# Kernel optimization log

Measured on AMD Instinct MI355X. Metric: run time of the kernel, lower is better.

## Reference

```python
"""Hybrid decoder trunk: DEPTH post-norm (DeepNorm) layers, each with Hymba-style
parallel head groups (multi-scale retention group + DSA-style indexer-selected
sparse attention group) sharing one combined input projection and one output
projection, followed by a dense SwiGLU FFN.

Inputs : x (BATCH, SEQ, D_MODEL) float32, positions (BATCH, SEQ) int32,
         per-layer parameters stacked on a leading DEPTH axis.
Output : (BATCH, SEQ, D_MODEL) float32.
"""
import jax, jax.numpy as jnp
from jax import lax
import numpy as np

D_MODEL = 1024
BATCH = 16
SEQ = 2048
DEPTH = 2

RET_HEADS = 4
RET_HEAD_DIM = 128
ATT_HEADS = 4
ATT_HEAD_DIM = 128
IDX_HEADS = 8
IDX_DIM = 64
RET_WIDTH = RET_HEADS * RET_HEAD_DIM
ATT_WIDTH = ATT_HEADS * ATT_HEAD_DIM
MIX_WIDTH = RET_WIDTH + ATT_WIDTH
FFN_HIDDEN = -(-(8 * D_MODEL) // (3 * 256)) * 256
TOPK_MAX = 256
ROPE_THETA = 10000.0
RET_CHUNK = 128
IDX_BLOCK = 128
ATT_BLOCK = 32
LN_EPS = 1e-5
DEEPNORM_ALPHA = (2.0 * DEPTH) ** 0.25
DEEPNORM_BETA = (8.0 * DEPTH) ** -0.25

IN_SIZES = (RET_WIDTH, RET_WIDTH, RET_WIDTH, RET_WIDTH,
            ATT_WIDTH, ATT_WIDTH, ATT_WIDTH,
            IDX_HEADS * IDX_DIM, IDX_DIM, IDX_HEADS)
IN_COLS = sum(IN_SIZES)
IN_SPLITS = tuple(int(s) for s in np.cumsum(IN_SIZES)[:-1])


def rope(x, positions):
    """Rotary embedding over the full head dim. x (B,S,H,d), positions (B,S)."""
    d = x.shape[-1]
    inv_freq = ROPE_THETA ** (-jnp.arange(0, d, 2, dtype=jnp.float32) / d)
    ang = positions.astype(jnp.float32)[..., None] * inv_freq
    cos = jnp.cos(ang)[:, :, None, :].astype(x.dtype)
    sin = jnp.sin(ang)[:, :, None, :].astype(x.dtype)
    x1, x2 = x[..., : d // 2], x[..., d // 2:]
    return jnp.concatenate([x1 * cos - x2 * sin, x1 * sin + x2 * cos], axis=-1)


def layer_norm(x, g, b):
    xf = x.astype(jnp.float32)
    mu = jnp.mean(xf, axis=-1, keepdims=True)
    var = jnp.mean(jnp.square(xf - mu), axis=-1, keepdims=True)
    y = (xf - mu) * lax.rsqrt(var + LN_EPS)
    return (y * g.astype(jnp.float32) + b.astype(jnp.float32)).astype(x.dtype)


def retention_chunkwise(q, k, v):
    """Causal multi-scale retention, chunkwise-recurrent form.
    q,k,v (B,S,H,d) -> (B,S,H,d). Per-head decay gamma_h = 1 - 2^(-5-h)."""
    B, S, H, d = q.shape
    C = RET_CHUNK
    N = S // C
    log_g = jnp.log(1.0 - 2.0 ** (-5.0 - jnp.arange(H, dtype=jnp.float32)))
    pos = jnp.arange(C, dtype=jnp.float32)
    rel = pos[:, None] - pos[None, :]
    decay_intra = jnp.where(rel >= 0,
                            jnp.exp(log_g[:, None, None] * jnp.maximum(rel, 0.0)),
                            0.0)
    decay_q = jnp.exp(log_g[:, None] * (pos + 1.0))
    decay_k = jnp.exp(log_g[:, None] * (C - 1.0 - pos))
    decay_chunk = jnp.exp(log_g * C)

    def to_chunks(t):
        return t.astype(jnp.float32).reshape(B, N, C, H, d).transpose(1, 0, 3, 2, 4)

    qc, kc, vc = to_chunks(q), to_chunks(k) * (d ** -0.5), to_chunks(v)
    scores = jnp.einsum('nbhid,nbhjd->nbhij', qc, kc) * decay_intra
    inner = jnp.einsum('nbhij,nbhjd->nbhid', scores, vc)
    kv = jnp.einsum('nbhjd,nbhje->nbhde', kc * decay_k[:, :, None], vc)

    def step(state, kv_n):
        return decay_chunk[:, None, None] * state + kv_n, state

    _, prev = lax.scan(step, jnp.zeros((B, H, d, d), jnp.float32), kv)
    cross = jnp.einsum('nbhid,nbhde->nbhie', qc, prev) * decay_q[:, :, None]
    out = inner + cross
    return out.transpose(1, 0, 3, 2, 4).reshape(B, S, H, d)


def indexer_topk(q_idx, k_idx, w_idx, topk):
    """Lightning indexer: I[t,s] = sum_h w[t,h] relu(q_idx[t,h].k_idx[s]), causal,
    top-k admissible keys per query. q_idx (B,S,HI,DI), k_idx (B,S,DI),
    w_idx (B,S,HI) -> selected key indices (B,S,topk) int32."""
    B, S, HI, DI = q_idx.shape
    nblk = S // IDX_BLOCK
    qf = q_idx.astype(jnp.float32) * (DI ** -0.5)
    kf = k_idx.astype(jnp.float32)
    wf = w_idx.astype(jnp.float32) * (HI ** -0.5)
    key_pos = jnp.arange(S)
    q_blocks = qf.reshape(B, nblk, IDX_BLOCK, HI, DI).swapaxes(0, 1)
    w_blocks = wf.reshape(B, nblk, IDX_BLOCK, HI).swapaxes(0, 1)
    q_pos = jnp.arange(S).reshape(nblk, IDX_BLOCK)

    def block(args):
        qb, wb, pb = args
        logits = jax.nn.relu(jnp.einsum('bqhd,bsd->bqhs', qb, kf))
        score = jnp.einsum('bqh,bqhs->bqs', wb, logits)
        score = jnp.where(key_pos[None, None, :] <= pb[None, :, None], score, -jnp.inf)
        _, sel = lax.top_k(score, topk)
        return sel.astype(jnp.int32)

    sel = lax.map(block, (q_blocks, w_blocks, q_pos))
    return sel.swapaxes(0, 1).reshape(B, S, topk)


def sparse_attention(q, k, v, sel):
    """Softmax attention over gathered selected keys. q,k,v (B,S,H,dh),
    sel (B,S,K) -> (B,S,H,dh). Selected indices beyond the query are masked."""
    B, S, H, dh = q.shape
    K = sel.shape[-1]
    nblk = S // ATT_BLOCK
    q_blocks = q.reshape(B, nblk, ATT_BLOCK, H, dh).swapaxes(0, 1)
    s_blocks = sel.reshape(B, nblk, ATT_BLOCK, K).swapaxes(0, 1)
    q_pos = jnp.arange(S).reshape(nblk, ATT_BLOCK)
    gather = jax.vmap(lambda t, i: t[i])

    def block(args):
        qb, sb, pb = args
        kb = gather(k, sb)
        vb = gather(v, sb)
        s = jnp.einsum('bqhd,bqkhd->bhqk', qb, kb).astype(jnp.float32) * (dh ** -0.5)
        valid = sb <= pb[None, :, None]
        s = jnp.where(valid[:, None, :, :], s, -jnp.inf)
        p = jax.nn.softmax(s, axis=-1).astype(vb.dtype)
        return jnp.einsum('bhqk,bqkhd->bqhd', p, vb)

    out = lax.map(block, (q_blocks, s_blocks, q_pos))
    return out.swapaxes(0, 1).reshape(B, S, H, dh)


def hybrid_layer(x, positions, w_in, ret_gn_gain, w_out, ln_mix_gain, ln_mix_bias,
                 w_gate_up, w_down, ln_ffn_gain, ln_ffn_bias):
    B, S, _ = x.shape
    topk = min(TOPK_MAX, S // 4)
    proj = x @ w_in
    rq, rk, rv, rg, aq, ak, av, iq, ik, iw = jnp.split(proj, IN_SPLITS, axis=-1)

    rq = rope(rq.reshape(B, S, RET_HEADS, RET_HEAD_DIM), positions)
    rk = rope(rk.reshape(B, S, RET_HEADS, RET_HEAD_DIM), positions)
    rv = rv.reshape(B, S, RET_HEADS, RET_HEAD_DIM)
    ret = retention_chunkwise(rq, rk, rv)
    mu = jnp.mean(ret, axis=-1, keepdims=True)
    var = jnp.mean(jnp.square(ret - mu), axis=-1, keepdims=True)
    ret = ((ret - mu) * lax.rsqrt(var + LN_EPS)).reshape(B, S, RET_WIDTH)
    ret = (ret * ret_gn_gain.astype(jnp.float32)).astype(x.dtype)
    ret = jax.nn.silu(rg) * ret

    aq = rope(aq.reshape(B, S, ATT_HEADS, ATT_HEAD_DIM), positions)
    ak = rope(ak.reshape(B, S, ATT_HEADS, ATT_HEAD_DIM), positions)
    av = av.reshape(B, S, ATT_HEADS, ATT_HEAD_DIM)
    iq = rope(iq.reshape(B, S, IDX_HEADS, IDX_DIM), positions)
    ik = rope(ik[:, :, None, :], positions)[:, :, 0, :]
    sel = indexer_topk(iq, ik, iw, topk)
    att = sparse_attention(aq, ak, av, sel).reshape(B, S, ATT_WIDTH)

    mix = jnp.concatenate([ret, att], axis=-1) @ w_out
    x = layer_norm(DEEPNORM_ALPHA * x + mix, ln_mix_gain, ln_mix_bias)

    gate, up = jnp.split(x @ w_gate_up, 2, axis=-1)
    ffn = (jax.nn.silu(gate) * up) @ w_down
    return layer_norm(DEEPNORM_ALPHA * x + ffn, ln_ffn_gain, ln_ffn_bias)


def setup_inputs(seed: int = 0) -> dict:
    key = jax.random.key(seed)
    ks = jax.random.split(key, 12)
    f32 = jnp.float32
    x = jax.random.normal(ks[0], (BATCH, SEQ, D_MODEL), f32)
    start = jax.random.randint(ks[1], (BATCH, 1), 0, 4096, dtype=jnp.int32)
    positions = (start + jnp.arange(SEQ, dtype=jnp.int32)[None, :]).astype(jnp.int32)
    w_in = jax.random.normal(ks[2], (DEPTH, D_MODEL, IN_COLS), f32) * D_MODEL ** -0.5
    ret_gn_gain = 1.0 + 0.02 * jax.random.normal(ks[3], (DEPTH, RET_WIDTH), f32)
    w_out = jax.random.normal(ks[4], (DEPTH, MIX_WIDTH, D_MODEL), f32) * (MIX_WIDTH ** -0.5 * DEEPNORM_BETA)
    ln_mix_gain = 1.0 + 0.02 * jax.random.normal(ks[5], (DEPTH, D_MODEL), f32)
    ln_mix_bias = 0.02 * jax.random.normal(ks[6], (DEPTH, D_MODEL), f32)
    w_gate_up = jax.random.normal(ks[7], (DEPTH, D_MODEL, 2 * FFN_HIDDEN), f32) * D_MODEL ** -0.5
    w_down = jax.random.normal(ks[8], (DEPTH, FFN_HIDDEN, D_MODEL), f32) * (FFN_HIDDEN ** -0.5 * DEEPNORM_BETA)
    ln_ffn_gain = 1.0 + 0.02 * jax.random.normal(ks[9], (DEPTH, D_MODEL), f32)
    ln_ffn_bias = 0.02 * jax.random.normal(ks[10], (DEPTH, D_MODEL), f32)
    return {"x": x, "positions": positions, "w_in": w_in, "ret_gn_gain": ret_gn_gain,
            "w_out": w_out, "ln_mix_gain": ln_mix_gain, "ln_mix_bias": ln_mix_bias,
            "w_gate_up": w_gate_up, "w_down": w_down,
            "ln_ffn_gain": ln_ffn_gain, "ln_ffn_bias": ln_ffn_bias}


def reference(x, positions, w_in, ret_gn_gain, w_out, ln_mix_gain, ln_mix_bias,
              w_gate_up, w_down, ln_ffn_gain, ln_ffn_bias):
    for layer in range(DEPTH):
        x = hybrid_layer(x, positions, w_in[layer], ret_gn_gain[layer], w_out[layer],
                         ln_mix_gain[layer], ln_mix_bias[layer], w_gate_up[layer],
                         w_down[layer], ln_ffn_gain[layer], ln_ffn_bias[layer])
    return x
```

## Files before the change

kernel.hip:

```cpp
#include <hip/hip_runtime.h>
#include <hip/hip_cooperative_groups.h>
#include <cstdio>
#include <cstdint>
namespace cg = cooperative_groups;
__device__ __forceinline__ int opaque_tid() { int t = threadIdx.x; asm volatile("" : "+v"(t)); return t; }

namespace pg8 {
#define PG8_LAS __attribute__((address_space(3)))
typedef unsigned short bf16_t;
typedef short bf16x8 __attribute__((ext_vector_type(8)));
typedef float f32x4 __attribute__((ext_vector_type(4)));
typedef unsigned u32x4 __attribute__((ext_vector_type(4)));
constexpr int BM = 256, BK = 64, HALF = 128, HTB = HALF * BK * 2  , STAGE_BYTES = 8 * HTB, NXCD = 8, WGM = 8;

__host__ __device__ __forceinline__ int lds_byte(int r, int c) { const int st = (r >> 4) * 2 + (c >> 5), rr = r & 15, cc = c & 31, ob = rr * 64 + cc * 2; return st * 1024 + (ob ^ (((ob >> 9) & 1) << 5)); }
__host__ __device__ __forceinline__ void stage_rc(int b, int& R, int& C) { const int st = b / 1024, sb = b % 1024, swz = sb ^ (((sb >> 9) & 1) << 5); R = (st >> 1) * 16 + swz / 64; C = (st & 1) * 32 + (swz % 64) / 2; }
__host__ __device__ __forceinline__ int perm32(int rho) { const int n = rho >> 4, i = rho & 15; return 8 * (i >> 2) + 4 * n + (i & 3); }

struct Unit { int pm, pn; };
struct Gemm { const bf16_t* A; const bf16_t* Bt; int M, N, K; };

struct StaticOrder {
    int nM, nN, nwg, G, c;
    __host__ __device__ void init(int M, int N, int G_, int c_) { nM = M / BM; nN = N / BM; nwg = nM * nN; G = G_; c = c_; }
    __host__ __device__ bool next(int i, Unit& u) const {
        const long L = (long)i * G + c; if (L >= nwg) return false;
        int wgid = (int)L; { const int q = nwg / NXCD, r = nwg % NXCD, xcd = wgid % NXCD, off = wgid / NXCD; wgid = (xcd < r ? xcd * (q + 1) : r * (q + 1) + (xcd - r) * q) + off; }
        const int nig = WGM * nN, gid = wgid / nig, fm = gid * WGM, gsz = (nM - fm) < WGM ? (nM - fm) : WGM;
        u.pm = fm + ((wgid % nig) % gsz); u.pn = (wgid % nig) / gsz; return true;
    }
    __device__ __forceinline__ void a_ready(const Unit&) const {}
    __device__ __forceinline__ void done(const Unit&) const {}
};

__device__ __forceinline__ unsigned cvt_pk_bf16(float lo, float hi) { unsigned r; asm volatile("v_cvt_pk_bf16_f32 %0, %1, %2" : "=v"(r) : "v"(lo), "v"(hi)); return r; }
typedef float f32x2 __attribute__((ext_vector_type(2)));

typedef unsigned u32x2 __attribute__((ext_vector_type(2)));
__device__ __forceinline__ float silu_f(float x) { return x * __builtin_amdgcn_rcpf(1.0f + __builtin_amdgcn_exp2f(-1.4426950408889634f * x)); }

struct EpiProj {
    static constexpr bool PERM = false, AFTER_DRAIN = false;
    unsigned char* D; const float* r128; const float* r64;
    static constexpr size_t MB = 1u << 20, O_RQ = 0, O_RK = 32 * MB, O_RV = 64 * MB, O_RG = 96 * MB, O_AQ = 128 * MB, O_AK = 160 * MB, O_AV = 192 * MB, O_IQ = 224 * MB, O_IK = 256 * MB, O_IW = 260 * MB;
    __device__ __forceinline__ void operator()(const f32x4 (&acc)[2][2][4][2], const Unit& u, int wr, int wc, int fr, int fq) const {
        const int pn = u.pn; const int rowb = u.pm * BM + wr * 64 + fr;
        if (pn < 4 || (pn >= 8 && pn < 12)) {
            const bool isatt = pn >= 8, isk = (pn & 2) != 0; const float sc = (!isatt && isk) ? 0.08838834764831845f : 1.0f;
            const int i0 = 16 * wc + 4 * fq;
#pragma unroll
            for (int ai = 0; ai < 2; ++ai)
#pragma unroll
                for (int m = 0; m < 4; ++m) {
                    const int row = rowb + ai * HALF + m * 16;
                    const f32x4 cs0 = *(const f32x4*)(r128 + ((size_t)row * 64 + i0) * 2), cs1 = *(const f32x4*)(r128 + ((size_t)row * 64 + i0) * 2 + 4);
                    const float c[4] = {cs0[0], cs0[2], cs1[0], cs1[2]}, s[4] = {cs0[1], cs0[3], cs1[1], cs1[3]};
#pragma unroll
                    for (int bj = 0; bj < 2; ++bj) {
                        const f32x4 x1 = acc[ai][bj][m][0], x2 = acc[ai][bj][m][1]; float o1[4], o2[4];
#pragma unroll
                        for (int j = 0; j < 4; ++j) { o1[j] = (x1[j] * c[j] - x2[j] * s[j]) * sc; o2[j] = (x1[j] * s[j] + x2[j] * c[j]) * sc; }
                        const int head = 2 * (pn & 1) + bj; bf16_t* dst;
                        if (!isatt) dst = (bf16_t*)(D + (isk ? O_RK : O_RQ)) + (size_t)row * 512 + head * 128;
                        else dst = (bf16_t*)(D + (isk ? O_AK : O_AQ)) + ((size_t)((row >> 11) * 4 + head) * 2048 + (row & 2047)) * 128;
                        u32x2 w1, w2; w1.x = cvt_pk_bf16(o1[0], o1[1]); w1.y = cvt_pk_bf16(o1[2], o1[3]); w2.x = cvt_pk_bf16(o2[0], o2[1]); w2.y = cvt_pk_bf16(o2[2], o2[3]);
                        *(u32x2*)(dst + i0) = w1; *(u32x2*)(dst + 64 + i0) = w2;
                    }
                }
        } else if (pn < 14) {
            const bool isg = (pn == 6 || pn == 7), isav = pn >= 12;
            bf16_t* base = (bf16_t*)(D + (isav ? O_AV : (isg ? O_RG : O_RV)));
#pragma unroll
            for (int ai = 0; ai < 2; ++ai)
#pragma unroll
                for (int m = 0; m < 4; ++m) {
                    const int row = rowb + ai * HALF + m * 16;
#pragma unroll
                    for (int bj = 0; bj < 2; ++bj) {
                        f32x4 v0 = acc[ai][bj][m][0], v1 = acc[ai][bj][m][1];
                        if (isg) {
#pragma unroll
                            for (int j = 0; j < 4; ++j) { v0[j] = silu_f(v0[j]); v1[j] = silu_f(v1[j]); }
                        }
                        const int col = (pn & 1) * 256 + bj * HALF + wc * 32 + 8 * fq;
                        bf16_t* dst = isav ? base + ((size_t)((row >> 11) * 4 + (col >> 7)) * 2048 + (row & 2047)) * 128 + (col & 127) : base + (size_t)row * 512 + col;
                        u32x4 w; w.x = cvt_pk_bf16(v0[0], v0[1]); w.y = cvt_pk_bf16(v0[2], v0[3]); w.z = cvt_pk_bf16(v1[0], v1[1]); w.w = cvt_pk_bf16(v1[2], v1[3]);
                        *(u32x4*)dst = w;
                    }
                }
        } else {
            const int i0 = 16 * (wc & 1) + 4 * fq;
#pragma unroll
            for (int ai = 0; ai < 2; ++ai)
#pragma unroll
                for (int m = 0; m < 4; ++m) {
                    const int row = rowb + ai * HALF + m * 16;
                    if (pn < 16 || wc < 2) {
                        const f32x4 cs0 = *(const f32x4*)(r64 + ((size_t)row * 32 + i0) * 2), cs1 = *(const f32x4*)(r64 + ((size_t)row * 32 + i0) * 2 + 4);
                        const float c[4] = {cs0[0], cs0[2], cs1[0], cs1[2]}, s[4] = {cs0[1], cs0[3], cs1[1], cs1[3]};
#pragma unroll
                        for (int bj = 0; bj < 2; ++bj) {
                            if (pn == 16 && bj == 1) continue;
                            const f32x4 x1 = acc[ai][bj][m][0], x2 = acc[ai][bj][m][1]; float o1[4], o2[4];
                            const float sc = pn < 16 ? 0.125f : 1.0f;
#pragma unroll
                            for (int j = 0; j < 4; ++j) { o1[j] = (x1[j] * c[j] - x2[j] * s[j]) * sc; o2[j] = (x1[j] * s[j] + x2[j] * c[j]) * sc; }
                            bf16_t* dst = pn < 16 ? (bf16_t*)(D + O_IQ) + (size_t)row * 512 + (4 * (pn - 14) + 2 * bj + (wc >> 1)) * 64 : (bf16_t*)(D + O_IK) + (size_t)row * 64;
                            u32x2 w1, w2; w1.x = cvt_pk_bf16(o1[0], o1[1]); w1.y = cvt_pk_bf16(o1[2], o1[3]); w2.x = cvt_pk_bf16(o2[0], o2[1]); w2.y = cvt_pk_bf16(o2[2], o2[3]);
                            *(u32x2*)(dst + i0) = w1; *(u32x2*)(dst + 32 + i0) = w2;
                        }
                    } else if (wc == 2 && fq < 2) {
                        *(f32x4*)((float*)(D + O_IW) + (size_t)row * 8 + 4 * fq) = acc[ai][0][m][0] * 0.35355339059327373f;
                    }
                }
        }
    }
};
struct EpiRes {
    static constexpr bool PERM = false, AFTER_DRAIN = false;
    const float* base; float* out; float alpha;
    __device__ __forceinline__ void operator()(const f32x4 (&acc)[2][2][4][2], const Unit& u, int wr, int wc, int fr, int fq) const {
        const int rowb = u.pm * BM + wr * 64 + fr, colb = u.pn * BM + wc * 32 + 4 * fq;
#pragma unroll
        for (int ai = 0; ai < 2; ++ai)
#pragma unroll
            for (int m = 0; m < 4; ++m) { const size_t off = (size_t)(rowb + ai * HALF + m * 16) * 1024 + colb;
#pragma unroll
                for (int bj = 0; bj < 2; ++bj)
#pragma unroll
                    for (int n = 0; n < 2; ++n) { const f32x4 b = *(const f32x4*)(base + off + bj * HALF + n * 16); *(f32x4*)(out + off + bj * HALF + n * 16) = b * alpha + acc[ai][bj][m][n]; } }
    }
};
struct EpiSwiGLU {
    static constexpr bool PERM = false, AFTER_DRAIN = false;
    bf16_t* h;
    __device__ __forceinline__ void operator()(const f32x4 (&acc)[2][2][4][2], const Unit& u, int wr, int wc, int fr, int fq) const {
        const int rowb = u.pm * BM + wr * 64 + fr, colb = u.pn * 128 + wc * 32 + 8 * fq;
#pragma unroll
        for (int ai = 0; ai < 2; ++ai)
#pragma unroll
            for (int m = 0; m < 4; ++m) {
                const f32x4 g0 = acc[ai][0][m][0], g1 = acc[ai][0][m][1], u0 = acc[ai][1][m][0], u1 = acc[ai][1][m][1]; float o[8];
#pragma unroll
                for (int j = 0; j < 4; ++j) { o[j] = silu_f(g0[j]) * u0[j]; o[4 + j] = silu_f(g1[j]) * u1[j]; }
                u32x4 w; w.x = cvt_pk_bf16(o[0], o[1]); w.y = cvt_pk_bf16(o[2], o[3]); w.z = cvt_pk_bf16(o[4], o[5]); w.w = cvt_pk_bf16(o[6], o[7]);
                *(u32x4*)(h + (size_t)(rowb + ai * HALF + m * 16) * 2816 + colb) = w;
            }
    }
};
template <class Epi, class Sched, bool ALIGN_EPI = false, bool SP2 = false>
__device__ __forceinline__ void gemm_phase(PG8_LAS unsigned char* lds, const Gemm g, const Sched& S, const Epi& E) {
    const int tid = opaque_tid(), wid = __builtin_amdgcn_readfirstlane(tid >> 6), lane = tid & 63, wr = wid >> 2, wc = wid & 3, fr = lane & 15, fq = lane >> 4;
    const int K = g.K, nt = K / BK;
    unsigned voffA[2], voffB[2];
#pragma unroll
    for (int i = 0; i < 2; ++i) { int R, C; stage_rc(tid * 16 + i * 8192, R, C); const int Rb = Epi::PERM ? ((R & ~31) + perm32(R & 31)) : R;
        voffA[i] = (unsigned)(R * K + C) * 2u; voffB[i] = (unsigned)(Rb * K + C) * 2u; }
    const size_t kstep = (size_t)(BK * 2);
    const size_t hstep = (size_t)HALF * K * 2;
    const size_t tstep = 2 * hstep;
    const unsigned ldsw = (unsigned)wid * 1024u;
    const int aoff = lds_byte(wr * 64 + fr, fq * 8), boff = lds_byte(wc * 32 + fr, fq * 8);
#define PG8_SA(b, h) (((b) * 2 + (h)) * HTB)
#define PG8_SB(b, h) ((4 + (b) * 2 + (h)) * HTB)
#define PG8_STAGE(bufoff, gbase, voff) do { _Pragma("unroll") for (int _i = 0; _i < 2; ++_i) \
        __builtin_amdgcn_global_load_lds((const unsigned*)((const char*)(gbase) + (voff)[_i]), (PG8_LAS unsigned*)(lds + (bufoff) + ldsw + _i * 8192), 16, 0, 0); } while (0)
#define PG8_LDA(dst, b, h) do { _Pragma("unroll") for (int m = 0; m < 4; ++m) _Pragma("unroll") for (int k = 0; k < 2; ++k) dst[m][k] = *(const PG8_LAS bf16x8*)(lds + PG8_SA(b, h) + aoff + m * 2048 + k * 1024); } while (0)
#define PG8_LDB(dst, b, h) do { _Pragma("unroll") for (int n = 0; n < 2; ++n) _Pragma("unroll") for (int k = 0; k < 2; ++k) dst[n][k] = *(const PG8_LAS bf16x8*)(lds + PG8_SB(b, h) + boff + n * 2048 + k * 1024); } while (0)
#define PG8_MMA(ai, bj, At, Bt) do { __builtin_amdgcn_s_setprio(1); _Pragma("unroll") for (int m = 0; m < 4; ++m) _Pragma("unroll") for (int n = 0; n < 2; ++n) _Pragma("unroll") for (int k = 0; k < 2; ++k) \
        acc[ai][bj][m][n] = __builtin_amdgcn_mfma_f32_16x16x32_bf16(Bt[n][k], At[m][k], acc[ai][bj][m][n], 0, 0, 0); __builtin_amdgcn_s_setprio(0); } while (0)
#define PG8_WAIT_V(n) asm volatile("s_waitcnt vmcnt(" #n ")" ::: "memory")
#define PG8_WAIT_L(n) asm volatile("s_waitcnt lgkmcnt(" #n ")" ::: "memory")
#define PG8_BAR __builtin_amdgcn_s_barrier()
#define PG8_SCHED __builtin_amdgcn_sched_barrier(0)
    Unit cur, nxt; int ui = 0;
    if (!S.next(0, cur)) return;
    f32x4 acc[2][2][4][2];
#pragma unroll
    for (int a = 0; a < 2; ++a)
#pragma unroll
        for (int b = 0; b < 2; ++b)
#pragma unroll
            for (int m = 0; m < 4; ++m)
#pragma unroll
                for (int n = 0; n < 2; ++n) acc[a][b][m][n] = (f32x4){0.f, 0.f, 0.f, 0.f};
    bf16x8 At[4][2], B0[2][2], B1[2][2];
    const char* cA = (const char*)g.A + (size_t)cur.pm * tstep; const char* cB = (const char*)g.Bt + (size_t)cur.pn * tstep;
    S.a_ready(cur);
    if constexpr (SP2) {
        PG8_STAGE(PG8_SB(0, 0), cB, voffB); PG8_STAGE(PG8_SB(0, 1), cB + hstep, voffB); PG8_STAGE(PG8_SA(0, 0), cA, voffA); PG8_STAGE(PG8_SA(0, 1), cA + hstep, voffA);
        if (wr == 1) PG8_BAR;
        PG8_WAIT_V(2); PG8_BAR;
        PG8_STAGE(PG8_SB(1, 0), cB + kstep, voffB); PG8_STAGE(PG8_SA(1, 0), cA + kstep, voffA); PG8_STAGE(PG8_SB(1, 1), cB + hstep + kstep, voffB);
        PG8_WAIT_V(6); PG8_BAR;
    } else {
        PG8_STAGE(PG8_SB(0, 0), cB, voffB); PG8_STAGE(PG8_SA(0, 0), cA, voffA); PG8_STAGE(PG8_SB(0, 1), cB + hstep, voffB); PG8_STAGE(PG8_SA(0, 1), cA + hstep, voffA);
        if (wr == 1) PG8_BAR;
        PG8_WAIT_V(4); PG8_BAR;
        PG8_STAGE(PG8_SB(1, 0), cB + kstep, voffB); PG8_STAGE(PG8_SA(1, 0), cA + kstep, voffA); PG8_STAGE(PG8_SB(1, 1), cB + hstep + kstep, voffB);
        PG8_WAIT_V(6); PG8_BAR;
    }
    for (;;) {
        const bool has_next = S.next(ui + 1, nxt);
        const char* nA = has_next ? (const char*)g.A + (size_t)nxt.pm * tstep : cA; const char* nB = has_next ? (const char*)g.Bt + (size_t)nxt.pn * tstep : cB;
        for (int t = 0; t < nt; t += 2) {
            const bool last = (t == nt - 2);
            const char* a1 = cA + (size_t)(t + 1) * kstep;
            const char* a2 = last ? nA : cA + (size_t)(t + 2) * kstep; const char* b2 = last ? nB : cB + (size_t)(t + 2) * kstep;
            const char* a3 = a2 + kstep; const char* b3 = b2 + kstep;
            if (last && has_next) S.a_ready(nxt);
            if constexpr (SP2) {
            PG8_LDB(B0, 0, 0); PG8_LDB(B1, 0, 1); PG8_SCHED; PG8_LDA(At, 0, 0); PG8_STAGE(PG8_SA(1, 1), a1 + hstep, voffA);
            PG8_WAIT_V(8); PG8_WAIT_L(0); PG8_BAR; PG8_MMA(0, 0, At, B0); PG8_MMA(0, 1, At, B1); PG8_BAR; PG8_SCHED;
            PG8_LDA(At, 0, 1); PG8_STAGE(PG8_SB(0, 0), b2, voffB); PG8_STAGE(PG8_SB(0, 1), b2 + hstep, voffB); PG8_STAGE(PG8_SA(0, 0), a2, voffA);
            PG8_WAIT_V(8); PG8_WAIT_L(0); PG8_BAR; PG8_MMA(1, 0, At, B0); PG8_MMA(1, 1, At, B1); PG8_BAR; PG8_SCHED;
            PG8_LDB(B0, 1, 0); PG8_LDB(B1, 1, 1); PG8_SCHED; PG8_LDA(At, 1, 0); PG8_STAGE(PG8_SA(0, 1), a2 + hstep, voffA);
            PG8_WAIT_V(8); PG8_WAIT_L(0); PG8_BAR; PG8_MMA(0, 0, At, B0); PG8_MMA(0, 1, At, B1); PG8_BAR; PG8_SCHED;
            PG8_LDA(At, 1, 1); PG8_STAGE(PG8_SB(1, 0), b3, voffB); PG8_STAGE(PG8_SB(1, 1), b3 + hstep, voffB); PG8_STAGE(PG8_SA(1, 0), a3, voffA);
            PG8_WAIT_V(8); PG8_WAIT_L(0); PG8_BAR; PG8_MMA(1, 0, At, B0); PG8_MMA(1, 1, At, B1); PG8_BAR; PG8_SCHED;
            } else {
            PG8_LDB(B0, 0, 0); PG8_SCHED; PG8_LDA(At, 0, 0); PG8_STAGE(PG8_SA(1, 1), a1 + hstep, voffA);
            PG8_WAIT_L(8); PG8_BAR; PG8_WAIT_L(0); PG8_MMA(0, 0, At, B0); PG8_BAR; PG8_SCHED;
            PG8_LDB(B1, 0, 1); PG8_STAGE(PG8_SB(0, 0), b2, voffB);
            PG8_BAR; PG8_WAIT_L(0); PG8_MMA(0, 1, At, B1); PG8_BAR;
            PG8_LDA(At, 0, 1); PG8_STAGE(PG8_SA(0, 0), a2, voffA);
            PG8_BAR; PG8_WAIT_L(0); PG8_MMA(1, 0, At, B0); PG8_BAR; PG8_SCHED;
            PG8_STAGE(PG8_SB(0, 1), b2 + hstep, voffB);
            PG8_WAIT_V(6); PG8_BAR; PG8_MMA(1, 1, At, B1); PG8_BAR;
            PG8_LDB(B0, 1, 0); PG8_SCHED; PG8_LDA(At, 1, 0); PG8_STAGE(PG8_SA(0, 1), a2 + hstep, voffA);
            PG8_WAIT_L(8); PG8_BAR; PG8_WAIT_L(0); PG8_MMA(0, 0, At, B0); PG8_BAR; PG8_SCHED;
            PG8_LDB(B1, 1, 1); PG8_STAGE(PG8_SB(1, 0), b3, voffB);
            PG8_BAR; PG8_WAIT_L(0); PG8_MMA(0, 1, At, B1); PG8_BAR;
            PG8_LDA(At, 1, 1); PG8_STAGE(PG8_SA(1, 0), a3, voffA);
            PG8_BAR; PG8_WAIT_L(0); PG8_MMA(1, 0, At, B0); PG8_BAR; PG8_SCHED;
            PG8_STAGE(PG8_SB(1, 1), b3 + hstep, voffB);
            PG8_WAIT_V(6); PG8_BAR; PG8_MMA(1, 1, At, B1); PG8_BAR;
            }
        }
        if constexpr (ALIGN_EPI) { if (wr == 0) PG8_BAR; }
        if constexpr (!Epi::AFTER_DRAIN) { E(acc, cur, wr, wc, fr, fq); S.done(cur); }
        if (!has_next) break;
#pragma unroll
        for (int a = 0; a < 2; ++a)
#pragma unroll
            for (int b = 0; b < 2; ++b)
#pragma unroll
                for (int m = 0; m < 4; ++m)
#pragma unroll
                    for (int n = 0; n < 2; ++n) acc[a][b][m][n] = (f32x4){0.f, 0.f, 0.f, 0.f};
        cur = nxt; cA = nA; cB = nB; ++ui;
        if constexpr (ALIGN_EPI) { if (wr == 1) PG8_BAR; }
    }
    PG8_WAIT_V(0);
    if constexpr (!ALIGN_EPI) { if (wr == 0) PG8_BAR; }
    PG8_BAR;
    if constexpr (Epi::AFTER_DRAIN) { E.fused(acc, cur, wr, wc, fr, fq, lds, wid, lane); S.done(cur); }
#undef PG8_SA
#undef PG8_SB
#undef PG8_STAGE
#undef PG8_LDA
#undef PG8_LDB
#undef PG8_MMA
#undef PG8_WAIT_V
#undef PG8_WAIT_L
#undef PG8_BAR
#undef PG8_SCHED
}
}

#define GAS __attribute__((address_space(1)))
#define LAS __attribute__((address_space(3)))
typedef unsigned short bf16;
typedef unsigned v4u __attribute__((ext_vector_type(4)));
typedef unsigned v2u __attribute__((ext_vector_type(2)));
typedef float f32x4 __attribute__((ext_vector_type(4)));
typedef float f32x16 __attribute__((ext_vector_type(16)));
typedef short bf16x8 __attribute__((ext_vector_type(8)));
typedef unsigned long long u64;

constexpr int BATCH = 16, SEQ = 2048, DM = 1024, DEPTH = 2, M = BATCH * SEQ;
constexpr int IN_COLS = 4168, IN_POS = 4352, FFN = 2816, TOPK = 256;
constexpr float LN_EPS = 1e-5f;
constexpr float DN_ALPHA = 1.4142135623730951f;
constexpr size_t MiB = 1u << 20;
constexpr size_t WS_CTL = 0, CTL_BYTES = 1 * MiB;
constexpr size_t WS_WIN = 1 * MiB, WS_WOUT = 10 * MiB, WS_WGU = 12 * MiB, WS_WDN = 23 * MiB;
constexpr size_t WS_R128 = 29 * MiB, WS_R64 = 45 * MiB;
constexpr size_t WS_B = 53 * MiB;
constexpr size_t WS_C = 117 * MiB;
constexpr size_t WS_D = 245 * MiB;
constexpr size_t D_RQ = 0, D_RK = 32 * MiB, D_RV = 64 * MiB, D_RG = 96 * MiB, D_AQ = 128 * MiB, D_AK = 160 * MiB, D_AV = 192 * MiB, D_IQ = 224 * MiB, D_IK = 256 * MiB, D_IW = 260 * MiB;
constexpr size_t D_H = 0, D_X1B = 176 * MiB;
constexpr size_t WS_END = 506 * MiB;
constexpr size_t O_KV = 0, O_MASK = 64 * MiB;

struct Args { const void* in[11]; float* out; unsigned char* ws; int layer, ph_lo, ph_hi, pad; };

__device__ __forceinline__ unsigned f2bf(float f) { unsigned u = __builtin_bit_cast(unsigned, f); return (u + 0x7fffu + ((u >> 16) & 1u)) >> 16; }
__device__ __forceinline__ unsigned pk2(float lo, float hi) { return f2bf(lo) | (f2bf(hi) << 16); }
__device__ __forceinline__ float bf2f(unsigned short b) { return __builtin_bit_cast(float, (unsigned)b << 16); }
__device__ __forceinline__ float wave_sum(float v) {
#pragma unroll
    for (int o = 1; o < 64; o <<= 1) v += __shfl_xor(v, o);
    return v;
}

__device__ __forceinline__ int map_in(int p) {
    const int pn = p >> 8, q = p & 255;
    if (pn < 4 || (pn >= 8 && pn < 12)) { const int blk = q >> 7, q7 = q & 127, wc = q7 >> 5, n = (q7 >> 4) & 1, r = q7 & 15; return pn * 256 + blk * 128 + 64 * n + 16 * wc + r; }
    if (pn < 14) { const int g = q >> 5, q5 = q & 31, n = q5 >> 4, fq = (q5 >> 2) & 3, j = q5 & 3; return pn * 256 + g * 32 + 8 * fq + 4 * n + j; }
    if (pn < 16 || q < 64) { const int B = q >> 6, q6 = q & 63, w = q6 >> 5, n = (q6 >> 4) & 1, r = q6 & 15; return pn * 256 + B * 64 + 32 * n + 16 * w + r; }
    if (q < 72) return 4096 + q;
    return -1;
}
__device__ __forceinline__ int map_gu(int p) { const int pn = p >> 8, q = p & 255, bj = q >> 7, q7 = q & 127, wc = q7 >> 5, n = (q7 >> 4) & 1, fq = (q7 >> 2) & 3, j = q7 & 3; return bj * FFN + pn * 128 + 32 * wc + 8 * fq + 4 * n + j; }
template <int MAP> __device__ __forceinline__ void transpose_item(const float* W, int K, int Nsrc, bf16* WT, LAS float* scr, int item, int nblk, int lane) {
    const int kb = item / nblk, nb = item % nblk, k0 = 64 * kb, n0 = 32 * nb;
    const int p = n0 + (lane & 31); const int sc = MAP == 0 ? p : (MAP == 1 ? map_in(p) : map_gu(p));
#pragma unroll 8
    for (int i = 0; i < 32; ++i) { const int kk = 2 * i + (lane >> 5); scr[kk * 33 + (lane & 31)] = sc >= 0 ? W[(size_t)(k0 + kk) * Nsrc + sc] : 0.f; }
    asm volatile("s_waitcnt lgkmcnt(0)" ::: "memory");
    const int c = lane & 7;
#pragma unroll
    for (int j = 0; j < 4; ++j) { const int n = (lane >> 3) + 8 * j; const LAS float* s = scr + (8 * c) * 33 + n;
        v4u o; o.x = pk2(s[0 * 33], s[1 * 33]); o.y = pk2(s[2 * 33], s[3 * 33]); o.z = pk2(s[4 * 33], s[5 * 33]); o.w = pk2(s[6 * 33], s[7 * 33]);
        *(v4u*)(WT + (size_t)(n0 + n) * K + k0 + 8 * c) = o; }
    asm volatile("s_waitcnt lgkmcnt(0)" ::: "memory");
}
__device__ __forceinline__ void convert_weights(const Args& a, int layer, int gw, int ngw, LAS float* scr, int lane) {
    const float* w_in = (const float*)a.in[2] + (size_t)layer * DM * IN_COLS; const float* w_out = (const float*)a.in[4] + (size_t)layer * DM * DM;
    const float* w_gu = (const float*)a.in[7] + (size_t)layer * DM * 2 * FFN; const float* w_dn = (const float*)a.in[8] + (size_t)layer * FFN * DM;
    bf16* WIN = (bf16*)(a.ws + WS_WIN); bf16* WOUT = (bf16*)(a.ws + WS_WOUT); bf16* WGU = (bf16*)(a.ws + WS_WGU); bf16* WDN = (bf16*)(a.ws + WS_WDN);
    constexpr int I_IN = (DM / 64) * (IN_POS / 32), I_OUT = (DM / 64) * (DM / 32), I_GU = (DM / 64) * (2 * FFN / 32), I_DN = (FFN / 64) * (DM / 32);
    for (int it = gw; it < I_IN + I_OUT + I_GU + I_DN; it += ngw) {
        int r = it;
        if (r < I_IN) { transpose_item<1>(w_in, DM, IN_COLS, WIN, scr, r, IN_POS / 32, lane); continue; } r -= I_IN;
        if (r < I_OUT) { transpose_item<0>(w_out, DM, DM, WOUT, scr, r, DM / 32, lane); continue; } r -= I_OUT;
        if (r < I_GU) { transpose_item<2>(w_gu, DM, 2 * FFN, WGU, scr, r, 2 * FFN / 32, lane); continue; } r -= I_GU;
        transpose_item<0>(w_dn, FFN, DM, WDN, scr, r, DM / 32, lane);
    }
}
__device__ __forceinline__ void convert_x_and_rope(const Args& a, int gt, int ngt) {
    const float* x = (const float*)a.in[0]; bf16* xb = (bf16*)(a.ws + WS_B);
    for (size_t i = gt; i < (size_t)M * DM / 8; i += ngt) { const f32x4 v0 = *(const f32x4*)(x + i * 8), v1 = *(const f32x4*)(x + i * 8 + 4);
        v4u o; o.x = pk2(v0[0], v0[1]); o.y = pk2(v0[2], v0[3]); o.z = pk2(v1[0], v1[1]); o.w = pk2(v1[2], v1[3]); *(v4u*)(xb + i * 8) = o; }
    const int* pos = (const int*)a.in[1]; float* r128 = (float*)(a.ws + WS_R128); float* r64 = (float*)(a.ws + WS_R64);
    for (int i = gt; i < M * 64; i += ngt) { const int row = i >> 6, f = i & 63;
        const float inv = (float)exp2(-(double)f * (13.287712379549449 / 64.0));
        const float ang = (float)pos[row] * inv;
        double rev = (double)ang * 0.15915494309189535; rev -= floor(rev); if (rev > 0.5) rev -= 1.0;
        const float r = (float)(rev * 6.283185307179586);
        const float c = cosf(r), s = sinf(r);
        r128[(size_t)i * 2] = c; r128[(size_t)i * 2 + 1] = s;
        if ((f & 1) == 0) { r64[((size_t)row * 32 + (f >> 1)) * 2] = c; r64[((size_t)row * 32 + (f >> 1)) * 2 + 1] = s; } }
}
__device__ __forceinline__ void ln_rows(const float* in, const float* g, const float* bta, float* outf, bf16* outb, int gw, int ngw, int lane) {
    f32x4 gv[4], bv[4];
#pragma unroll
    for (int j = 0; j < 4; ++j) { gv[j] = *(const f32x4*)(g + 4 * lane + 256 * j); bv[j] = *(const f32x4*)(bta + 4 * lane + 256 * j); }
    for (int m = gw; m < M; m += ngw) {
        const f32x4* xr = (const f32x4*)(in + (size_t)m * DM) + lane; f32x4 v[4]; float s = 0.f;
#pragma unroll
        for (int j = 0; j < 4; ++j) { v[j] = xr[64 * j]; s += (v[j][0] + v[j][1]) + (v[j][2] + v[j][3]); }
        const float mean = wave_sum(s) * (1.f / DM); float s2 = 0.f;
#pragma unroll
        for (int j = 0; j < 4; ++j) { v[j] = v[j] - mean; s2 += (v[j][0] * v[j][0] + v[j][1] * v[j][1]) + (v[j][2] * v[j][2] + v[j][3] * v[j][3]); }
        const float rstd = 1.f / sqrtf(wave_sum(s2) * (1.f / DM) + LN_EPS);
#pragma unroll
        for (int j = 0; j < 4; ++j) { const f32x4 y = v[j] * rstd * gv[j] + bv[j];
            *((f32x4*)(outf + (size_t)m * DM) + lane + 64 * j) = y;
            if (outb) { v2u o; o.x = pk2(y[0], y[1]); o.y = pk2(y[2], y[3]); *((v2u*)(outb + (size_t)m * DM) + lane + 64 * j) = o; } }
    }
}

__device__ __forceinline__ unsigned okey(float f) { const unsigned u = __builtin_bit_cast(unsigned, f); return (u & 0x80000000u) ? ~u : (u | 0x80000000u); }

constexpr int TS = 272;
constexpr int TILE_B = 128 * TS;
__device__ __forceinline__ int crow(int r, int hi) { return (r & 3) + 8 * (r >> 2) + 4 * hi; }
__device__ __forceinline__ void mm128(f32x16 (&acc)[2], const LAS unsigned char* A, const LAS unsigned char* Bt, int wr, int wc, int r32, int hi) {
    const LAS unsigned char* ap = A + (32 * wr + r32) * TS + hi * 16; const LAS unsigned char* bp = Bt + (64 * wc + r32) * TS + hi * 16;
#pragma unroll
    for (int s = 0; s < 8; ++s) {
        const bf16x8 av = *(const LAS bf16x8*)(ap + s * 32), b0 = *(const LAS bf16x8*)(bp + s * 32), b1 = *(const LAS bf16x8*)(bp + 32 * TS + s * 32);
        acc[0] = __builtin_amdgcn_mfma_f32_32x32x16_bf16(av, b0, acc[0], 0, 0, 0); acc[1] = __builtin_amdgcn_mfma_f32_32x32x16_bf16(av, b1, acc[1], 0, 0, 0);
    }
}
__device__ __forceinline__ void tile_load_nat(LAS unsigned char* T, const bf16* g, int ld, int tid) {
#pragma unroll
    for (int i = 0; i < 4; ++i) { const int row = (tid >> 4) + 32 * i, ch = tid & 15; *(LAS v4u*)(T + row * TS + ch * 16) = *(const v4u*)(g + (size_t)row * ld + ch * 8); }
}
template <bool SC> __device__ __forceinline__ void tile_load_tr(LAS unsigned char* T, const bf16* g, int ld, int tid, float sc) {
    const int j = tid & 127;
#pragma unroll
    for (int i = 0; i < 4; ++i) { const int c8 = (tid >> 7) + 4 * i; const v4u v = *(const v4u*)(g + (size_t)j * ld + c8 * 8);
#pragma unroll
        for (int q = 0; q < 8; ++q) { unsigned x = (v[q >> 1] >> ((q & 1) * 16)) & 0xffffu; if (SC) x = f2bf(bf2f((unsigned short)x) * sc);
            *(LAS unsigned short*)(T + (c8 * 8 + q) * TS + j * 2) = (unsigned short)x; } }
}
__device__ __forceinline__ void ret_kv_phase(LAS unsigned char* lds, const Args& a, int blk, int nblk) {
    const int tid = opaque_tid(), lane = tid & 63, wid = __builtin_amdgcn_readfirstlane(tid >> 6), r32 = lane & 31, hi = lane >> 5, wr = wid >> 1, wc = wid & 1;
    LAS unsigned char* Tv = lds; LAS unsigned char* Tk = lds + TILE_B;
    const bf16* rk = (const bf16*)(a.ws + WS_D + D_RK); const bf16* rv = (const bf16*)(a.ws + WS_D + D_RV); float* kvT = (float*)((unsigned char*)a.out + O_KV);
    for (int it = blk; it < 1024; it += nblk) {
        const int n = it & 15, h = (it >> 4) & 3, b = it >> 6;
        if (n == 15) continue;
        const float l2g = log2f(1.0f - exp2f(-5.0f - (float)h));
        const size_t row0 = (size_t)b * SEQ + n * 128;
        tile_load_tr<false>(Tv, rv + row0 * 512 + h * 128, 512, tid, 1.f);
        tile_load_tr<true>(Tk, rk + row0 * 512 + h * 128, 512, tid, exp2f((float)(127 - (tid & 127)) * l2g));
        __syncthreads();
        f32x16 acc[2]; acc[0] = f32x16{}; acc[1] = f32x16{};
        mm128(acc, Tv, Tk, wr, wc, r32, hi);
        float* o = kvT + (size_t)it * 16384;
#pragma unroll
        for (int ct = 0; ct < 2; ++ct)
#pragma unroll
            for (int r = 0; r < 16; ++r) o[(32 * wr + crow(r, hi)) * 128 + 64 * wc + 32 * ct + r32] = acc[ct][r];
        __syncthreads();
    }
}
__device__ __forceinline__ void ret_out_phase(LAS unsigned char* lds, const Args& a, int blk, int nblk) {
    const int tid = opaque_tid(), lane = tid & 63, wid = __builtin_amdgcn_readfirstlane(tid >> 6), r32 = lane & 31, hi = lane >> 5, wr = wid >> 1, wc = wid & 1;
    LAS unsigned char* Tq = lds; LAS unsigned char* Tk = lds + TILE_B; LAS unsigned char* Tv = lds + 2 * TILE_B; LAS unsigned char* Tst = lds + 3 * TILE_B;
    LAS float* Of = (LAS float*)lds;
    unsigned char* D = a.ws + WS_D; const bf16* rq = (const bf16*)(D + D_RQ); const bf16* rk = (const bf16*)(D + D_RK); const bf16* rv = (const bf16*)(D + D_RV); const bf16* rg = (const bf16*)(D + D_RG);
    const float* kvT = (const float*)((const unsigned char*)a.out + O_KV); bf16* mix = (bf16*)(a.ws + WS_B); const float* gain = (const float*)a.in[3] + a.layer * 512;
    for (int it = blk; it < 1024; it += nblk) {
        const int n = it & 15, h = (it >> 4) & 3, b = it >> 6;
        const float l2g = log2f(1.0f - exp2f(-5.0f - (float)h));
        const size_t row0 = (size_t)b * SEQ + n * 128;
        tile_load_nat(Tq, rq + row0 * 512 + h * 128, 512, tid);
        tile_load_nat(Tk, rk + row0 * 512 + h * 128, 512, tid);
        tile_load_tr<false>(Tv, rv + row0 * 512 + h * 128, 512, tid, 1.f);
        if (n > 0) {
            f32x4 s[8];
#pragma unroll
            for (int k = 0; k < 8; ++k) s[k] = (f32x4){0.f, 0.f, 0.f, 0.f};
            for (int m = 0; m < n; ++m) { const float w = exp2f((float)(128 * (n - 1 - m)) * l2g); const f32x4* src = (const f32x4*)(kvT + (size_t)((it & ~15) + m) * 16384) + tid;
#pragma unroll
                for (int k = 0; k < 8; ++k) s[k] += src[512 * k] * w; }
#pragma unroll
            for (int k = 0; k < 8; ++k) { const int idx = tid + 512 * k, e = idx >> 5, d4 = idx & 31; v2u o; o.x = pk2(s[k][0], s[k][1]); o.y = pk2(s[k][2], s[k][3]); *(LAS v2u*)(Tst + e * TS + d4 * 8) = o; }
        }
        __syncthreads();
        f32x16 acc[2]; acc[0] = f32x16{}; acc[1] = f32x16{};
        mm128(acc, Tq, Tk, wr, wc, r32, hi);
        __syncthreads();
#pragma unroll
        for (int ct = 0; ct < 2; ++ct)
#pragma unroll
            for (int r = 0; r < 16; ++r) { const int i = 32 * wr + crow(r, hi), j = 64 * wc + 32 * ct + r32;
                const float p = i >= j ? acc[ct][r] * exp2f((float)(i - j) * l2g) : 0.f;
                *(LAS unsigned short*)(Tk + i * TS + j * 2) = (unsigned short)f2bf(p); }
        __syncthreads();
        acc[0] = f32x16{}; acc[1] = f32x16{};
        if (n > 0) {
            mm128(acc, Tq, Tst, wr, wc, r32, hi);
#pragma unroll
            for (int r = 0; r < 16; ++r) { const float dq = exp2f((float)(32 * wr + crow(r, hi) + 1) * l2g); acc[0][r] *= dq; acc[1][r] *= dq; }
        }
        mm128(acc, Tk, Tv, wr, wc, r32, hi);
        __syncthreads();
#pragma unroll
        for (int ct = 0; ct < 2; ++ct)
#pragma unroll
            for (int r = 0; r < 16; ++r) Of[(32 * wr + crow(r, hi)) * 132 + 64 * wc + 32 * ct + r32] = acc[ct][r];
        __syncthreads();
        const float g0 = gain[h * 128 + 2 * lane], g1 = gain[h * 128 + 2 * lane + 1];
#pragma unroll 4
        for (int rr = 0; rr < 16; ++rr) { const int row = 16 * wid + rr;
            const float v0 = Of[row * 132 + 2 * lane], v1 = Of[row * 132 + 2 * lane + 1];
            const float mean = wave_sum(v0 + v1) * (1.f / 128.f); const float d0 = v0 - mean, d1 = v1 - mean;
            const float rs = 1.0f / sqrtf(wave_sum(d0 * d0 + d1 * d1) * (1.f / 128.f) + LN_EPS);
            const unsigned gg = *(const unsigned*)(rg + (row0 + row) * 512 + h * 128 + 2 * lane);
            *(unsigned*)(mix + (row0 + row) * 1024 + h * 128 + 2 * lane) = pk2(d0 * rs * g0 * bf2f((unsigned short)(gg & 0xffffu)), d1 * rs * g1 * bf2f((unsigned short)(gg >> 16))); }
        __syncthreads();
    }
}
constexpr int SROW = 2052;
__device__ __forceinline__ void idx_phase(LAS unsigned char* lds, const Args& a, int blk, int nblk) {
    const int tid = opaque_tid(), lane = tid & 63, wid = __builtin_amdgcn_readfirstlane(tid >> 6), c = lane & 15, g = lane >> 4;
    LAS float* Sc = (LAS float*)lds;
    unsigned char* D = a.ws + WS_D; const bf16* iq = (const bf16*)(D + D_IQ); const bf16* ik = (const bf16*)(D + D_IK); const float* iw = (const float*)(D + D_IW);
    u64* mask = (u64*)((unsigned char*)a.out + O_MASK);
    for (int it = blk; it < BATCH * 64; it += nblk) {
        const int b = it >> 6, qb = it & 63;
        for (int half = 0; half < 2; ++half) {
            const int q0 = qb * 32 + half * 16, ntile = q0 / 16 + 1;
            {
                const size_t rowq = (size_t)b * SEQ + q0 + c;
                bf16x8 qf[8][2];
#pragma unroll
                for (int h = 0; h < 8; ++h) { qf[h][0] = *(const bf16x8*)(iq + rowq * 512 + h * 64 + g * 8); qf[h][1] = *(const bf16x8*)(iq + rowq * 512 + h * 64 + 32 + g * 8); }
                const f32x4 w0 = *(const f32x4*)(iw + rowq * 8), w1 = *(const f32x4*)(iw + rowq * 8 + 4);
                const float wv[8] = {w0[0], w0[1], w0[2], w0[3], w1[0], w1[1], w1[2], w1[3]};
                for (int kt = wid; kt < ntile; kt += 8) {
                    const size_t krow = (size_t)b * SEQ + kt * 16 + c;
                    const bf16x8 kf0 = *(const bf16x8*)(ik + krow * 64 + g * 8), kf1 = *(const bf16x8*)(ik + krow * 64 + 32 + g * 8);
                    f32x4 sc = (f32x4){0.f, 0.f, 0.f, 0.f};
#pragma unroll
                    for (int h = 0; h < 8; ++h) { f32x4 ac = __builtin_amdgcn_mfma_f32_16x16x32_bf16(kf0, qf[h][0], (f32x4){0.f, 0.f, 0.f, 0.f}, 0, 0, 0);
                        ac = __builtin_amdgcn_mfma_f32_16x16x32_bf16(kf1, qf[h][1], ac, 0, 0, 0);
#pragma unroll
                        for (int r = 0; r < 4; ++r) sc[r] = fmaf(wv[h], fmaxf(ac[r], 0.f), sc[r]); }
#pragma unroll
                    for (int r = 0; r < 4; ++r) sc[r] += 0.0f;
                    *(LAS f32x4*)(Sc + c * SROW + kt * 16 + 4 * g) = sc;
                }
            }
            __syncthreads();
            for (int u = 0; u < 2; ++u) {
                const int cq = 2 * wid + u, t = q0 + cq;
                unsigned key[32];
#pragma unroll
                for (int i = 0; i < 32; ++i) { const int idx = 64 * i + lane; key[i] = 0u; if (idx <= t) key[i] = okey(Sc[cq * SROW + idx]); }
                u64 myw = 0ull;
                if (t < TOPK) {
#pragma unroll
                    for (int i = 0; i < 32; ++i) { const u64 w = __ballot(64 * i + lane <= t); if (lane == i) myw = w; }
                } else {
                    const int imax = t / 64 + 1;
                    unsigned thr = 0u;
                    for (int bit = 31; bit >= 0; --bit) { const unsigned cand = thr | (1u << bit); int cnt = 0;
#pragma unroll
                        for (int gq = 0; gq < 4; ++gq) if (imax > 8 * gq) {
#pragma unroll
                            for (int i = 8 * gq; i < 8 * gq + 8; ++i) cnt += __popcll(__ballot(key[i] >= cand)); }
                        if (cnt >= TOPK) thr = cand; }
                    int cgt = 0;
#pragma unroll
                    for (int i = 0; i < 32; ++i) cgt += __popcll(__ballot(key[i] > thr));
                    const int need = TOPK - cgt; int eqc = 0;
#pragma unroll
                    for (int i = 0; i < 32; ++i) { const bool eq = key[i] == thr; const u64 em = __ballot(eq);
                        const int rank = eqc + (int)__builtin_amdgcn_mbcnt_hi((unsigned)(em >> 32), __builtin_amdgcn_mbcnt_lo((unsigned)em, 0u));
                        const u64 w = __ballot(key[i] > thr || (eq && rank < need)); eqc += __popcll(em); if (lane == i) myw = w; }
                }
                if (lane < 32) mask[((size_t)b * 32 + lane) * SEQ + t] = myw;
            }
            __syncthreads();
        }
    }
}

namespace att {
constexpr int D = 128, NW = 8, QBLK = 32, KVBLK = 64, QB = NW * QBLK, LDO = 1024;
constexpr int SHM_V = KVBLK * D * 2, SHM_K = KVBLK * D * 2;
constexpr int LDS_BYTES = 2 * SHM_V + 2 * SHM_K + NW * 64 * 4;
constexpr float SCALE = 0.08838834764831845f, THR = 8.f;
typedef short s16x4 __attribute__((ext_vector_type(4)));
#define KSWZ(row, colB) ((row) * 256 + ((colB) ^ (((row) & 7) << 4)))
#define SBAR() __builtin_amdgcn_sched_barrier(0)
__device__ __forceinline__ int v_st(int k, int c) { const int kk = (k & ~0xC) | ((k & 4) << 1) | ((k & 8) >> 1); return ((kk >> 3) * 4 + (c >> 5)) * 512 + ((kk & 7) * 32 + (c & 31)) * 2; }
__device__ __forceinline__ int v_rd_base(int lane) { return ((lane & 3) << 3) | (((lane >> 2) & 3) << 6) | (((lane >> 4) & 1) << 5) | (((lane >> 5) & 1) << 8); }
constexpr int v_rd_off(int d0, int ks, int half) { return d0 * 512 + ks * 4096 + half * 2048; }
__device__ __forceinline__ unsigned cvtpk(float lo, float hi) { unsigned r; asm volatile("v_cvt_pk_bf16_f32 %0, %1, %2" : "=v"(r) : "v"(lo), "v"(hi)); return r; }
__device__ __forceinline__ bf16x8 load8(const bf16* p) { return *reinterpret_cast<const bf16x8*>(p); }
__device__ __forceinline__ void mask_bits(f32x16& p0, f32x16& p1, u64 mw, int hi) {
    const float NEG = -__builtin_inff();
    const unsigned lo = (unsigned)mw >> (4 * hi), h2 = (unsigned)(mw >> 32) >> (4 * hi);
#pragma unroll
    for (int r = 0; r < 16; ++r) { const int c = (r & 3) + 8 * (r >> 2);
        if (!((lo >> c) & 1u)) p0[r] = NEG;
        if (!((h2 >> c) & 1u)) p1[r] = NEG; }
}
__device__ __forceinline__ void partialSM(f32x16& p0, f32x16& p1, float& m_reg, float& mn, float& alpha) {
    float pmax = p0[0]; for (int r = 1; r < 16; ++r) pmax = fmaxf(pmax, p0[r]); for (int r = 0; r < 16; ++r) pmax = fmaxf(pmax, p1[r]);
    { auto rr = __builtin_amdgcn_permlane32_swap(__float_as_uint(pmax), __float_as_uint(pmax), false, false);
      pmax = fmaxf(__uint_as_float(rr[0]), __uint_as_float(rr[1])); }
    constexpr float C2 = 1.4426950408889634f * SCALE;
    if (__builtin_expect(__all((pmax - m_reg) * SCALE <= THR), 1)) { mn = m_reg; alpha = 1.f; }
    else { mn = fmaxf(m_reg, pmax); alpha = __builtin_amdgcn_exp2f((m_reg - mn) * C2); m_reg = mn; }
    const float mnL = -mn * C2;
    for (int r = 0; r < 16; ++r) p0[r] = fmaf(p0[r], C2, mnL); for (int r = 0; r < 16; ++r) p1[r] = fmaf(p1[r], C2, mnL);
    for (int r = 0; r < 16; ++r) p0[r] = __builtin_amdgcn_exp2f(p0[r]);
}
__device__ __forceinline__ void finishSM(f32x16& p0, f32x16& p1, float alpha, float& l_reg, bf16x8& pa0, bf16x8& pa1, bf16x8& pa2, bf16x8& pa3) {
    for (int r = 0; r < 16; ++r) p1[r] = __builtin_amdgcn_exp2f(p1[r]);
    float ps = 0; for (int r = 0; r < 16; ++r) ps += p0[r]; for (int r = 0; r < 16; ++r) ps += p1[r];
    { auto rr = __builtin_amdgcn_permlane32_swap(__float_as_uint(ps), __float_as_uint(ps), false, false);
      ps = __uint_as_float(rr[0]) + __uint_as_float(rr[1]); }
    l_reg = l_reg * alpha + ps;
#define PK4(P, B_, OUT) do { unsigned a0 = cvtpk(P[B_+0], P[B_+1]), a1 = cvtpk(P[B_+2], P[B_+3]);                          \
        unsigned b0 = cvtpk(P[B_+4], P[B_+5]), b1 = cvtpk(P[B_+6], P[B_+7]);                                             \
        auto r0 = __builtin_amdgcn_permlane32_swap(a0, b0, false, false); auto r1 = __builtin_amdgcn_permlane32_swap(a1, b1, false, false); \
        v4u w = {r0[0], r1[0], r0[1], r1[1]}; OUT = *reinterpret_cast<bf16x8*>(&w); } while (0)
    PK4(p0, 0, pa0); PK4(p0, 8, pa1); PK4(p1, 0, pa2); PK4(p1, 8, pa3);
#undef PK4
}
template <int KB>
__device__ __forceinline__ void qkt(f32x16& p0, f32x16& p1, const char* K_lds, int r32, int hi, const bf16x8* qr) {
    p0 = f32x16{}; p1 = f32x16{};
    const char* kb[4];
#pragma unroll
    for (int dd = 0; dd < 4; ++dd) kb[dd] = K_lds + KB * SHM_K + KSWZ(r32, (dd * 16 + hi * 8) * 2);
#pragma unroll
    for (int d0 = 0; d0 < 8; ++d0) { const char* a = kb[d0 & 3] + (d0 >> 2) * 128;
        bf16x8 b0 = *reinterpret_cast<const bf16x8*>(a);
        bf16x8 b1 = *reinterpret_cast<const bf16x8*>(a + 32 * 256);
        p0 = __builtin_amdgcn_mfma_f32_32x32x16_bf16(b0, qr[d0], p0, 0, 0, 0);
        p1 = __builtin_amdgcn_mfma_f32_32x32x16_bf16(b1, qr[d0], p1, 0, 0, 0); }
}
template <int VB>
__device__ __forceinline__ void pv_tile(f32x16* o, int vb0, bf16x8 pa0, bf16x8 pa1, bf16x8 pa2, bf16x8 pa3) {
#define TRRD(dst, off) asm volatile("ds_read_b64_tr_b16 %0, %1 offset:%2" : "=&v"(dst) : "v"(vb0), "i"(off) : "memory")
#define PV_D0(d0) do { s16x4 l0, l1, l2, l3, h0, h1, h2, h3; constexpr int b_ = VB * SHM_V + v_rd_off(d0, 0, 0); \
        TRRD(l0, b_); TRRD(h0, b_ + 2048); TRRD(l1, b_ + 4096); TRRD(h1, b_ + 6144); TRRD(l2, b_ + 8192); TRRD(h2, b_ + 10240); TRRD(l3, b_ + 12288); TRRD(h3, b_ + 14336); \
        asm volatile("s_waitcnt lgkmcnt(0)" ::: "memory"); SBAR(); \
        o[d0] = __builtin_amdgcn_mfma_f32_32x32x16_bf16(pa0, (bf16x8){l0[0], l0[1], l0[2], l0[3], h0[0], h0[1], h0[2], h0[3]}, o[d0], 0, 0, 0);   \
        o[d0] = __builtin_amdgcn_mfma_f32_32x32x16_bf16(pa1, (bf16x8){l1[0], l1[1], l1[2], l1[3], h1[0], h1[1], h1[2], h1[3]}, o[d0], 0, 0, 0);   \
        o[d0] = __builtin_amdgcn_mfma_f32_32x32x16_bf16(pa2, (bf16x8){l2[0], l2[1], l2[2], l2[3], h2[0], h2[1], h2[2], h2[3]}, o[d0], 0, 0, 0);   \
        o[d0] = __builtin_amdgcn_mfma_f32_32x32x16_bf16(pa3, (bf16x8){l3[0], l3[1], l3[2], l3[3], h3[0], h3[1], h3[2], h3[3]}, o[d0], 0, 0, 0); } while (0)
    PV_D0(0); PV_D0(1); PV_D0(2); PV_D0(3);
#undef PV_D0
#undef TRRD
}
struct BlockRef { const bf16* Q; const bf16* K; const bf16* V; bf16* O; const u64* Mk; int P0; };
struct Seam { bf16x8 qr[8]; bf16x8 st_v0, st_v1, st_k0, st_k1; };
#define ROW(p, k0, rr) ((p) + (size_t)((k0) + (rr)) * D + sc)
#define VMW() asm volatile("s_waitcnt vmcnt(0)" ::: "memory")
#define VMWN(n) asm volatile("s_waitcnt vmcnt(%0)" :: "i"(n) : "memory")
#define SLOAD_H(Kp, Vp, k0) do { S.st_v0 = load8(ROW(Vp, k0, sr)); S.st_v1 = load8(ROW(Vp, k0, 32 + sr)); S.st_k0 = load8(ROW(Kp, k0, sr)); S.st_k1 = load8(ROW(Kp, k0, 32 + sr)); } while (0)
#define SWRITE_HK(bf) do { *(bf16x8*)(K_lds + (bf) * SHM_K + kws) = S.st_k0; *(bf16x8*)(K_lds + (bf) * SHM_K + kws + 32 * 256) = S.st_k1; } while (0)
#define SWRITE_HV(bf) do { *(bf16x8*)(V_lds + (bf) * SHM_V + vst0) = S.st_v0; *(bf16x8*)(V_lds + (bf) * SHM_V + vst1) = S.st_v1; } while (0)
#define SWRITE_H(bf) do { SWRITE_HV(bf); SWRITE_HK(bf); } while (0)
__device__ __forceinline__ void prime(const BlockRef& cur, char* lds, Seam& S) {
    const int tid = opaque_tid(), wid = __builtin_amdgcn_readfirstlane(tid >> 6), lane = tid & 63, r32 = lane & 31, hi = lane >> 5;
    const int sr = tid >> 4, sc = (tid & 15) * 8, kws = KSWZ(sr, sc * 2); char* K_lds = lds + 2 * SHM_V;
    for (int d0 = 0; d0 < 8; ++d0) S.qr[d0] = load8(cur.Q + (size_t)(wid * QBLK + r32) * D + d0 * 16 + hi * 8);
    SLOAD_H(cur.K, cur.V, 0); VMW(); SWRITE_HK(0);
    __syncthreads();
}
__device__ __forceinline__ void block(const BlockRef& cur, const BlockRef& nxt, char* lds, Seam& S) {
    const int tid = opaque_tid(), wid = __builtin_amdgcn_readfirstlane(tid >> 6), lane = tid & 63, r32 = lane & 31, hi = lane >> 5;
    const int NT = (cur.P0 + QB) / KVBLK;
    char* V_lds = lds; char* K_lds = lds + 2 * SHM_V;
    float* ws = (float*)(lds + 2 * SHM_V + 2 * SHM_K) + wid * 64; float* li_l = ws, * al_l = ws + 32;
    float m_reg = -1e30f, l_reg = 0; f32x16 o[4] = {};
    const int sr = tid >> 4, sc = (tid & 15) * 8, vst0 = v_st(sr, sc), vst1 = v_st(32 + sr, sc), kws = KSWZ(sr, sc * 2);
    const int vb0 = (int)(uintptr_t)V_lds + v_rd_base(lane);
    const bf16* Kh = cur.K; const bf16* Vh = cur.V;
    const u64* mk = cur.Mk + wid * QBLK + r32;
#define RESC(a) do { if (__any((a) < 1.f)) { if (hi == 0) al_l[r32] = (a); asm volatile("s_waitcnt lgkmcnt(0)" ::: "memory");              \
                     for (int d_ = 0; d_ < 4; ++d_) for (int r = 0; r < 16; ++r) o[d_][r] *= al_l[crow(r, hi)]; } } while (0)
#define KBASE(t) ((t) * KVBLK)
#define SEAM_K0() do { VMWN(8); SWRITE_HK(0); SBAR(); } while (0)
    f32x16 pA0, pA1, pB0, pB1; float mnA, mnB, alA, alB; bf16x8 pa0, pa1, pa2, pa3; u64 mw;
    SWRITE_HV(0); SBAR();
    mw = mk[0];
    if (NT > 1) SLOAD_H(Kh, Vh, KBASE(1));
    SBAR(); qkt<0>(pA0, pA1, K_lds, r32, hi, S.qr);
    mask_bits(pA0, pA1, mw, hi); partialSM(pA0, pA1, m_reg, mnA, alA);
    if (NT > 1) { VMW(); SWRITE_H(1); }
    __syncthreads();
#define HALF_STEP(PX0, PX1, mnX, alX, PY0, PY1, alY, t, KB, VB, SB) do {                                                      \
        SBAR(); mw = mk[(size_t)(t) * SEQ]; qkt<KB>(PX0, PX1, K_lds, r32, hi, S.qr);                                          \
        finishSM(PY0, PY1, alY, l_reg, pa0, pa1, pa2, pa3); SBAR();                                                           \
        if ((t) + 1 < NT) { SLOAD_H(Kh, Vh, KBASE((t) + 1)); SBAR(); }                                                        \
        pv_tile<VB>(o, vb0, pa0, pa1, pa2, pa3); mask_bits(PX0, PX1, mw, hi); partialSM(PX0, PX1, m_reg, mnX, alX);         \
        __syncthreads();                                                                                                      \
        if ((t) + 1 < NT) { VMW(); SWRITE_H(SB); }                                                                            \
        RESC(alX); __syncthreads(); } while (0)
    for (int t = 1; t + 1 < NT; t += 2) {
        HALF_STEP(pB0, pB1, mnB, alB, pA0, pA1, alA, t, 1, 0, 0);
        HALF_STEP(pA0, pA1, mnA, alA, pB0, pB1, alB, t + 1, 0, 1, 1);
    }
    mw = mk[(size_t)(NT - 1) * SEQ];
    SBAR(); qkt<1>(pB0, pB1, K_lds, r32, hi, S.qr); SBAR();
    SLOAD_H(nxt.K, nxt.V, 0); SBAR();
#pragma unroll
    for (int d0 = 0; d0 < 8; ++d0) S.qr[d0] = load8(nxt.Q + (size_t)(wid * QBLK + r32) * D + d0 * 16 + hi * 8);
    SBAR();
    finishSM(pA0, pA1, alA, l_reg, pa0, pa1, pa2, pa3); SBAR();
    pv_tile<0>(o, vb0, pa0, pa1, pa2, pa3);
    mask_bits(pB0, pB1, mw, hi); partialSM(pB0, pB1, m_reg, mnB, alB); __syncthreads(); RESC(alB);
    finishSM(pB0, pB1, alB, l_reg, pa0, pa1, pa2, pa3); SBAR(); pv_tile<1>(o, vb0, pa0, pa1, pa2, pa3);
    SBAR(); SEAM_K0();
    if (hi == 0) li_l[r32] = l_reg; asm volatile("s_waitcnt lgkmcnt(0)" ::: "memory");
    float rli[16];
#pragma unroll
    for (int r = 0; r < 16; ++r) rli[r] = __builtin_amdgcn_rcpf(li_l[crow(r, hi)]);
    bf16* Ow = cur.O + (size_t)(wid * QBLK) * LDO;
#pragma unroll
    for (int r = 0; r < 16; ++r) { const int orow = crow(r, hi);
#pragma unroll
        for (int d0 = 0; d0 < 4; ++d0) { const float v = o[d0][r] * rli[r];
            const float vn = __shfl_xor(v, 1);
            if ((r32 & 1) == 0) *(unsigned*)(Ow + (size_t)orow * LDO + d0 * 32 + r32) = cvtpk(v, vn); } }
    __syncthreads();
#undef RESC
#undef KBASE
#undef SEAM_K0
#undef HALF_STEP
}
#undef ROW
#undef VMW
#undef VMWN
#undef SLOAD_H
#undef SWRITE_HK
#undef SWRITE_HV
#undef SWRITE_H
#undef KSWZ
#undef SBAR
__device__ __forceinline__ BlockRef make_ref(const Args& a, int bh, int qb) {
    unsigned char* Dp = a.ws + WS_D; BlockRef r; const int b = bh >> 2, h = bh & 3; const size_t hb = (size_t)bh * SEQ;
    r.Q = (const bf16*)(Dp + D_AQ) + (hb + (size_t)qb * QB) * D; r.K = (const bf16*)(Dp + D_AK) + hb * D; r.V = (const bf16*)(Dp + D_AV) + hb * D;
    r.O = (bf16*)(a.ws + WS_B) + ((size_t)b * SEQ + (size_t)qb * QB) * LDO + 512 + h * 128;
    r.Mk = (const u64*)((const unsigned char*)a.out + O_MASK) + (size_t)b * 32 * SEQ + qb * QB; r.P0 = qb * QB;
    return r;
}
__device__ __forceinline__ void phase(unsigned char* lds_generic, const Args& a, int blk, int nblk) {
    char* lds = (char*)lds_generic;
    constexpr int NITEM = BATCH * 4 * 4;
    int L = blk; if (L >= NITEM) return;
    int pass = 0; BlockRef cur = make_ref(a, L >> 2, L & 3);
    Seam S; prime(cur, lds, S);
    for (;;) {
        const bool more_pass = pass == 0, more_item = L + nblk < NITEM, last = !more_pass && !more_item;
        int Ln = L, passn = pass + 1; if (!more_pass) { passn = 0; Ln = more_item ? L + nblk : L; }
        const int x = Ln & 3; const BlockRef nxt = last ? cur : make_ref(a, Ln >> 2, passn ? 7 - x : x);
        block(cur, nxt, lds, S);
        if (last) break;
        cur = nxt; pass = passn; L = Ln;
    }
}
}
__global__ void __launch_bounds__(256) k_convert_w(Args a) {
    __shared__ float scr[4][64 * 33];
    const int lane = threadIdx.x & 63, wave = threadIdx.x >> 6;
    convert_weights(a, a.layer, blockIdx.x * 4 + wave, gridDim.x * 4, (LAS float*)scr[wave], lane);
}
__global__ void __launch_bounds__(256) k_convert_x(Args a) { convert_x_and_rope(a, blockIdx.x * 256 + threadIdx.x, gridDim.x * 256); }
__global__ void __launch_bounds__(256) k_ln(Args a) {
    const int lane = threadIdx.x & 63, gw = blockIdx.x * 4 + (threadIdx.x >> 6), ngw = gridDim.x * 4;
    if (a.ph_lo == 0) ln_rows(a.out, (const float*)a.in[5] + a.layer * DM, (const float*)a.in[6] + a.layer * DM, a.out, (bf16*)(a.ws + WS_D + D_X1B), gw, ngw, lane);
    else if (a.layer + 1 < DEPTH) ln_rows(a.out, (const float*)a.in[9] + a.layer * DM, (const float*)a.in[10] + a.layer * DM, (float*)(a.ws + WS_C), (bf16*)(a.ws + WS_B), gw, ngw, lane);
    else ln_rows(a.out, (const float*)a.in[9] + a.layer * DM, (const float*)a.in[10] + a.layer * DM, a.out, nullptr, gw, ngw, lane);
}
__global__ void __launch_bounds__(512, 2) k_gemm(Args a) {
    extern __shared__ __attribute__((aligned(16))) unsigned char lds[];
    PG8_LAS unsigned char* L = (PG8_LAS unsigned char*)lds;
    unsigned char* ws = a.ws; unsigned char* D = ws + WS_D;
    const float* xres = a.layer == 0 ? (const float*)a.in[0] : (const float*)(ws + WS_C);
    pg8::StaticOrder S;
    if (a.ph_lo == 1) {
        pg8::Gemm g{(const bf16*)(ws + WS_B), (const bf16*)(ws + WS_WIN), M, IN_POS, DM}; S.init(M, IN_POS, gridDim.x, blockIdx.x);
        pg8::EpiProj E{D, (const float*)(ws + WS_R128), (const float*)(ws + WS_R64)};
        static_assert(pg8::EpiProj::O_RK == D_RK && pg8::EpiProj::O_RV == D_RV && pg8::EpiProj::O_RG == D_RG && pg8::EpiProj::O_AQ == D_AQ && pg8::EpiProj::O_AK == D_AK && pg8::EpiProj::O_AV == D_AV && pg8::EpiProj::O_IQ == D_IQ && pg8::EpiProj::O_IK == D_IK && pg8::EpiProj::O_IW == D_IW, "projection map");
        pg8::gemm_phase<pg8::EpiProj, pg8::StaticOrder, true, true>(L, g, S, E);
    } else if (a.ph_lo == 2) {
        pg8::Gemm g{(const bf16*)(ws + WS_B), (const bf16*)(ws + WS_WOUT), M, DM, DM}; S.init(M, DM, gridDim.x, blockIdx.x);
        pg8::EpiRes E{xres, a.out, DN_ALPHA};
        pg8::gemm_phase<pg8::EpiRes, pg8::StaticOrder, true, true>(L, g, S, E);
    } else if (a.ph_lo == 3) {
        pg8::Gemm g{(const bf16*)(D + D_X1B), (const bf16*)(ws + WS_WGU), M, 2 * FFN, DM}; S.init(M, 2 * FFN, gridDim.x, blockIdx.x);
        pg8::EpiSwiGLU E{(bf16*)(D + D_H)};
        pg8::gemm_phase<pg8::EpiSwiGLU, pg8::StaticOrder, true, true>(L, g, S, E);
    } else {
        pg8::Gemm g{(const bf16*)(D + D_H), (const bf16*)(ws + WS_WDN), M, DM, FFN}; S.init(M, DM, gridDim.x, blockIdx.x);
        pg8::EpiRes E{a.out, a.out, DN_ALPHA};
        pg8::gemm_phase<pg8::EpiRes, pg8::StaticOrder, true, true>(L, g, S, E);
    }
}

#ifndef FAST_RET
#define FAST_RET 1
#endif
#ifndef FAST_IDX
#define FAST_IDX 1
#endif
#ifndef FAST_ATT
#define FAST_ATT 1
#endif
constexpr int LDS_BYTES = 147456;
__global__ void __launch_bounds__(512, 2) k_fast(Args a) {
    extern __shared__ __attribute__((aligned(16))) unsigned char lds[];
    LAS unsigned char* L = (LAS unsigned char*)lds;
    if (a.ph_lo == 20) ret_kv_phase(L, a, blockIdx.x, gridDim.x);
    else if (a.ph_lo == 21) idx_phase(L, a, blockIdx.x, gridDim.x);
    else if (a.ph_lo == 30) ret_out_phase(L, a, blockIdx.x, gridDim.x);
    else att::phase(lds, a, blockIdx.x, gridDim.x);
}
__device__ __forceinline__ float block_sum128(float v, float* red) {
    v = wave_sum(v); __syncthreads(); if ((threadIdx.x & 63) == 0) red[threadIdx.x >> 6] = v; __syncthreads(); return red[0] + red[1];
}
__global__ void __launch_bounds__(128) k_naive_ret(Args a) {
    __shared__ float sq[128], sk[128], red[2];
    unsigned char* D = a.ws + WS_D; const bf16* rq = (const bf16*)(D + D_RQ); const bf16* rk = (const bf16*)(D + D_RK); const bf16* rv = (const bf16*)(D + D_RV); const bf16* rg = (const bf16*)(D + D_RG);
    bf16* mix = (bf16*)(a.ws + WS_B); const float* gain = (const float*)a.in[3] + a.layer * 512;
    const int b = blockIdx.x >> 2, h = blockIdx.x & 3, e = threadIdx.x;
    const float gamma = 1.0f - exp2f(-5.0f - (float)h); const float gn = gain[h * 128 + e];
    float S[128];
#pragma unroll
    for (int d = 0; d < 128; ++d) S[d] = 0.f;
    for (int t = 0; t < SEQ; ++t) {
        const size_t row = (size_t)b * SEQ + t;
        sq[e] = bf2f(rq[row * 512 + h * 128 + e]); sk[e] = bf2f(rk[row * 512 + h * 128 + e]); const float v = bf2f(rv[row * 512 + h * 128 + e]);
        __syncthreads();
        float o = 0.f;
#pragma unroll
        for (int d = 0; d < 128; ++d) { S[d] = gamma * S[d] + sk[d] * v; o += sq[d] * S[d]; }
        const float mean = block_sum128(o, red) * (1.f / 128.f); const float dv = o - mean;
        const float var = block_sum128(dv * dv, red) * (1.f / 128.f);
        const float y = dv * (1.0f / sqrtf(var + LN_EPS)) * gn * bf2f(rg[row * 512 + h * 128 + e]);
        mix[row * 1024 + h * 128 + e] = (bf16)f2bf(y);
        __syncthreads();
    }
}
__global__ void __launch_bounds__(256) k_naive_idx(Args a) {
    __shared__ float sq[512]; __shared__ float sw[8]; __shared__ unsigned keys[SEQ]; __shared__ int cnt[4];
    unsigned char* D = a.ws + WS_D; const bf16* iq = (const bf16*)(D + D_IQ); const bf16* ik = (const bf16*)(D + D_IK); const float* iw = (const float*)(D + D_IW);
    u64* mask = (u64*)((unsigned char*)a.out + O_MASK);
    const int t = blockIdx.x, b = blockIdx.y, tid = threadIdx.x, lane = tid & 63, wave = tid >> 6; const size_t row = (size_t)b * SEQ + t;
    sq[tid] = bf2f(iq[row * 512 + tid]); sq[tid + 256] = bf2f(iq[row * 512 + 256 + tid]); if (tid < 8) sw[tid] = iw[row * 8 + tid];
    __syncthreads();
    unsigned key[8];
#pragma unroll
    for (int k = 0; k < 8; ++k) { const int s = tid + 256 * k; key[k] = 0u;
        if (s <= t) { float kf[64]; const bf16* kr = ik + ((size_t)b * SEQ + s) * 64;
#pragma unroll
            for (int d = 0; d < 64; ++d) kf[d] = bf2f(kr[d]);
            float sc = 0.f;
#pragma unroll
            for (int h = 0; h < 8; ++h) { float dot = 0.f;
#pragma unroll
                for (int d = 0; d < 64; ++d) dot += sq[h * 64 + d] * kf[d];
                sc += sw[h] * fmaxf(dot, 0.f); }
            key[k] = okey(sc + 0.0f); }
        keys[s] = key[k]; }
    __syncthreads();
    bool sel[8];
    if (t < TOPK) {
#pragma unroll
        for (int k = 0; k < 8; ++k) sel[k] = (tid + 256 * k) <= t;
    } else {
        unsigned thr = 0u;
        for (int bit = 31; bit >= 0; --bit) { const unsigned cand = thr | (1u << bit); int c = 0;
#pragma unroll
            for (int k = 0; k < 8; ++k) c += __popcll(__ballot(key[k] >= cand));
            __syncthreads(); if (lane == 0) cnt[wave] = c; __syncthreads();
            if (cnt[0] + cnt[1] + cnt[2] + cnt[3] >= TOPK) thr = cand; }
        int c = 0;
#pragma unroll
        for (int k = 0; k < 8; ++k) c += __popcll(__ballot(key[k] > thr));
        __syncthreads(); if (lane == 0) cnt[wave] = c; __syncthreads();
        const int need = TOPK - (cnt[0] + cnt[1] + cnt[2] + cnt[3]);
#pragma unroll
        for (int k = 0; k < 8; ++k) { const int s = tid + 256 * k; sel[k] = key[k] > thr;
            if (key[k] == thr) { int rank = 0; for (int s2 = 0; s2 < s; ++s2) rank += (keys[s2] == thr) ? 1 : 0; sel[k] = rank < need; } }
    }
#pragma unroll
    for (int k = 0; k < 8; ++k) { const u64 w = __ballot(sel[k]); if (lane == 0) mask[((size_t)b * 32 + 4 * k + wave) * SEQ + t] = w; }
}
__global__ void __launch_bounds__(256) k_naive_att(Args a) {
    __shared__ float sp[4][SEQ]; __shared__ float sqv[4][128];
    unsigned char* D = a.ws + WS_D; const bf16* aq = (const bf16*)(D + D_AQ); const bf16* ak = (const bf16*)(D + D_AK); const bf16* av = (const bf16*)(D + D_AV);
    const u64* mask = (const u64*)((const unsigned char*)a.out + O_MASK); bf16* mix = (bf16*)(a.ws + WS_B);
    const int t = blockIdx.x, b = blockIdx.y, lane = threadIdx.x & 63, h = threadIdx.x >> 6; const size_t hb = ((size_t)b * 4 + h) * SEQ;
    sqv[h][lane] = bf2f(aq[(hb + t) * 128 + lane]); sqv[h][lane + 64] = bf2f(aq[(hb + t) * 128 + 64 + lane]);
    __syncthreads();
    float mx = -INFINITY;
    for (int j = 0; j <= t / 64; ++j) { const u64 w = mask[((size_t)b * 32 + j) * SEQ + t]; const int s = 64 * j + lane; float sc = -INFINITY;
        if ((w >> lane) & 1ull) { const bf16* kr = ak + (hb + s) * 128; float dot = 0.f;
            for (int d = 0; d < 128; ++d) dot += sqv[h][d] * bf2f(kr[d]);
            sc = dot * 0.08838834764831845f; }
        sp[h][s] = sc; mx = fmaxf(mx, sc); }
#pragma unroll
    for (int o = 1; o < 64; o <<= 1) mx = fmaxf(mx, __shfl_xor(mx, o));
    __syncthreads();
    float l = 0.f, o0 = 0.f, o1 = 0.f;
    for (int s = 0; s < 64 * (t / 64 + 1); ++s) { const float sc = sp[h][s]; if (sc == -INFINITY) continue;
        const float p = __expf(sc - mx); l += p; const bf16* vr = av + (hb + s) * 128; o0 += p * bf2f(vr[lane]); o1 += p * bf2f(vr[64 + lane]); }
    const float il = 1.0f / l; const size_t row = (size_t)b * SEQ + t;
    mix[row * 1024 + 512 + h * 128 + lane] = (bf16)f2bf(o0 * il); mix[row * 1024 + 512 + h * 128 + 64 + lane] = (bf16)f2bf(o1 * il);
}


#ifndef MEGA
#define MEGA 1
#endif
__global__ void __launch_bounds__(512, 2) k_mega(Args a0) {
    extern __shared__ __attribute__((aligned(16))) unsigned char lds[];
    LAS unsigned char* L = (LAS unsigned char*)lds; PG8_LAS unsigned char* LG = (PG8_LAS unsigned char*)lds;
    cg::grid_group grid = cg::this_grid();
    const int blk = blockIdx.x, G = gridDim.x;
#define TIDS() const int tid = opaque_tid(), lane = tid & 63, wave = __builtin_amdgcn_readfirstlane(tid >> 6), gw = blk * 8 + wave, ngw = G * 8; (void)lane; (void)gw; (void)ngw
#define BAR() grid.sync()
    Args a = a0; a.layer = 0;
    unsigned char* ws = a.ws; unsigned char* D = ws + WS_D;
    { TIDS(); convert_weights(a, 0, gw, ngw, (LAS float*)(L + wave * 8448), lane); convert_x_and_rope(a, blk * 512 + tid, G * 512); }
    BAR();
    for (int layer = 0; layer < DEPTH; ++layer) {
        a.layer = layer;
        const float* xres = layer == 0 ? (const float*)a.in[0] : (const float*)(ws + WS_C);
        pg8::StaticOrder S;
        {
            pg8::Gemm g{(const bf16*)(ws + WS_B), (const bf16*)(ws + WS_WIN), M, IN_POS, DM}; S.init(M, IN_POS, G, blk);
            pg8::EpiProj E{D, (const float*)(ws + WS_R128), (const float*)(ws + WS_R64)};
            pg8::gemm_phase<pg8::EpiProj, pg8::StaticOrder, true, true>(LG, g, S, E);
        }
        BAR();
        ret_kv_phase(L, a, blk, G); idx_phase(L, a, blk, G);
        BAR();
        att::phase(lds, a, blk, G); ret_out_phase(L, a, blk, G);
        BAR();
        {
            pg8::Gemm g{(const bf16*)(ws + WS_B), (const bf16*)(ws + WS_WOUT), M, DM, DM}; S.init(M, DM, G, blk);
            pg8::EpiRes E{xres, a.out, DN_ALPHA};
            pg8::gemm_phase<pg8::EpiRes, pg8::StaticOrder, true, true>(LG, g, S, E);
        }
        BAR();
        { TIDS(); ln_rows(a.out, (const float*)a.in[5] + layer * DM, (const float*)a.in[6] + layer * DM, a.out, (bf16*)(D + D_X1B), gw, ngw, lane); }
        BAR();
        {
            pg8::Gemm g{(const bf16*)(D + D_X1B), (const bf16*)(ws + WS_WGU), M, 2 * FFN, DM}; S.init(M, 2 * FFN, G, blk);
            pg8::EpiSwiGLU E{(bf16*)(D + D_H)};
            pg8::gemm_phase<pg8::EpiSwiGLU, pg8::StaticOrder, true, true>(LG, g, S, E);
        }
        BAR();
        {
            pg8::Gemm g{(const bf16*)(D + D_H), (const bf16*)(ws + WS_WDN), M, DM, FFN}; S.init(M, DM, G, blk);
            pg8::EpiRes E{a.out, a.out, DN_ALPHA};
            pg8::gemm_phase<pg8::EpiRes, pg8::StaticOrder, true, true>(LG, g, S, E);
        }
        BAR();
        if (layer + 1 < DEPTH) {
            TIDS(); ln_rows(a.out, (const float*)a.in[9] + layer * DM, (const float*)a.in[10] + layer * DM, (float*)(ws + WS_C), (bf16*)(ws + WS_B), gw, ngw, lane);
            convert_weights(a, layer + 1, gw, ngw, (LAS float*)(L + wave * 8448), lane);
            BAR();
        } else {
            TIDS(); ln_rows(a.out, (const float*)a.in[9] + layer * DM, (const float*)a.in[10] + layer * DM, a.out, nullptr, gw, ngw, lane);
        }
    }
#undef BAR
}

extern "C" void kernel_launch(void* const* d_in, const int* in_sizes, int n_in, void* d_out, int out_size, void* d_ws, size_t ws_size, hipStream_t stream) {
    static int init = 0;
    if (!init) { init = 1;
        if (n_in != 11 || out_size != M * DM || ws_size < WS_END) fprintf(stderr, "kernel_launch: unexpected shapes: n_in %d out %d ws %zu (need >= %zu)\n", n_in, out_size, ws_size, (size_t)WS_END);
        (void)hipFuncSetAttribute((const void*)k_gemm, hipFuncAttributeMaxDynamicSharedMemorySize, 131072);
        (void)hipFuncSetAttribute((const void*)k_fast, hipFuncAttributeMaxDynamicSharedMemorySize, LDS_BYTES);
    }
    Args a{}; for (int i = 0; i < 11; ++i) a.in[i] = d_in[i]; a.out = (float*)d_out; a.ws = (unsigned char*)d_ws;
#if MEGA
    static int grid = 0;
    if (!grid) {
        int dev = 0, cus = 0, per_cu = 0; (void)hipGetDevice(&dev); (void)hipDeviceGetAttribute(&cus, hipDeviceAttributeMultiprocessorCount, dev);
        (void)hipFuncSetAttribute((const void*)k_mega, hipFuncAttributeMaxDynamicSharedMemorySize, LDS_BYTES);
        if (hipOccupancyMaxActiveBlocksPerMultiprocessor(&per_cu, (const void*)k_mega, 512, LDS_BYTES) != hipSuccess || per_cu < 1) { fprintf(stderr, "kernel_launch: occupancy query says %d blocks per CU\n", per_cu); per_cu = 1; }
        grid = cus * 1;
        if (grid <= 0) grid = 256;
    }
    { void* args[] = {&a}; const hipError_t e = hipLaunchCooperativeKernel((void*)k_mega, dim3(grid), dim3(512), args, LDS_BYTES, stream);
      if (e != hipSuccess) fprintf(stderr, "kernel_launch: cooperative launch failed: %s (grid %d)\n", hipGetErrorString(e), grid); }
    return;
#endif
    hipLaunchKernelGGL(k_convert_x, dim3(2048), dim3(256), 0, stream, a);
    for (int layer = 0; layer < DEPTH; ++layer) {
        a.layer = layer; a.ph_lo = 0; a.ph_hi = 0;
        hipLaunchKernelGGL(k_convert_w, dim3(1024), dim3(256), 0, stream, a);
        a.ph_lo = 1; hipLaunchKernelGGL(k_gemm, dim3(256), dim3(512), 131072, stream, a);
#if FAST_RET
        a.ph_lo = 20; hipLaunchKernelGGL(k_fast, dim3(256), dim3(512), LDS_BYTES, stream, a);
        a.ph_lo = 30; hipLaunchKernelGGL(k_fast, dim3(256), dim3(512), LDS_BYTES, stream, a);
#else
        hipLaunchKernelGGL(k_naive_ret, dim3(64), dim3(128), 0, stream, a);
#endif
#if FAST_IDX
        a.ph_lo = 21; hipLaunchKernelGGL(k_fast, dim3(256), dim3(512), LDS_BYTES, stream, a);
#else
        hipLaunchKernelGGL(k_naive_idx, dim3(SEQ, BATCH), dim3(256), 0, stream, a);
#endif
#if FAST_ATT
        a.ph_lo = 31; hipLaunchKernelGGL(k_fast, dim3(256), dim3(512), LDS_BYTES, stream, a);
#else
        hipLaunchKernelGGL(k_naive_att, dim3(SEQ, BATCH), dim3(256), 0, stream, a);
#endif
        a.ph_lo = 2; hipLaunchKernelGGL(k_gemm, dim3(256), dim3(512), 131072, stream, a);
        a.ph_lo = 0; hipLaunchKernelGGL(k_ln, dim3(2048), dim3(256), 0, stream, a);
        a.ph_lo = 3; hipLaunchKernelGGL(k_gemm, dim3(256), dim3(512), 131072, stream, a);
        a.ph_lo = 4; hipLaunchKernelGGL(k_gemm, dim3(256), dim3(512), 131072, stream, a);
        a.ph_lo = 1; hipLaunchKernelGGL(k_ln, dim3(2048), dim3(256), 0, stream, a);
    }
}
```

Before: 4.098 ms.

## Rewrite retention as recurrent bf16 state scan, restructure indexer, add XCD-hierarchical barrier

```diff
diff --git a/kernel.hip b/kernel.hip
--- a/kernel.hip
+++ b/kernel.hip
@@ -3,6 +3,7 @@
 #include <cstdio>
 #include <cstdint>
 namespace cg = cooperative_groups;
+template <class T> __device__ __forceinline__ T* opq(T* p) { asm volatile("" : "+s"(p)); return p; }
 __device__ __forceinline__ int opaque_tid() { int t = threadIdx.x; asm volatile("" : "+v"(t)); return t; }
 
 namespace pg8 {
@@ -294,6 +295,9 @@
 constexpr size_t WS_END = 506 * MiB;
 constexpr size_t O_KV = 0, O_MASK = 64 * MiB;
 
+#ifndef PROBE_DUP
+#define PROBE_DUP 0
+#endif
 struct Args { const void* in[11]; float* out; unsigned char* ws; int layer, ph_lo, ph_hi, pad; };
 
 __device__ __forceinline__ unsigned f2bf(float f) { unsigned u = __builtin_bit_cast(unsigned, f); return (u + 0x7fffu + ((u >> 16) & 1u)) >> 16; }
@@ -398,150 +402,264 @@
         for (int q = 0; q < 8; ++q) { unsigned x = (v[q >> 1] >> ((q & 1) * 16)) & 0xffffu; if (SC) x = f2bf(bf2f((unsigned short)x) * sc);
             *(LAS unsigned short*)(T + (c8 * 8 + q) * TS + j * 2) = (unsigned short)x; } }
 }
-__device__ __forceinline__ void ret_kv_phase(LAS unsigned char* lds, const Args& a, int blk, int nblk) {
-    const int tid = opaque_tid(), lane = tid & 63, wid = __builtin_amdgcn_readfirstlane(tid >> 6), r32 = lane & 31, hi = lane >> 5, wr = wid >> 1, wc = wid & 1;
-    LAS unsigned char* Tv = lds; LAS unsigned char* Tk = lds + TILE_B;
-    const bf16* rk = (const bf16*)(a.ws + WS_D + D_RK); const bf16* rv = (const bf16*)(a.ws + WS_D + D_RV); float* kvT = (float*)((unsigned char*)a.out + O_KV);
-    for (int it = blk; it < 1024; it += nblk) {
-        const int n = it & 15, h = (it >> 4) & 3, b = it >> 6;
-        if (n == 15) continue;
-        const float l2g = log2f(1.0f - exp2f(-5.0f - (float)h));
-        const size_t row0 = (size_t)b * SEQ + n * 128;
-        tile_load_tr<false>(Tv, rv + row0 * 512 + h * 128, 512, tid, 1.f);
-        tile_load_tr<true>(Tk, rk + row0 * 512 + h * 128, 512, tid, exp2f((float)(127 - (tid & 127)) * l2g));
+constexpr size_t O_ST = 72 * MiB;
+__device__ __forceinline__ unsigned cvtpk_c(float lo, float hi) { typedef float f2 __attribute__((ext_vector_type(2))); typedef __bf16 b2 __attribute__((ext_vector_type(2))); f2 v = {lo, hi}; b2 r = __builtin_convertvector(v, b2); return __builtin_bit_cast(unsigned, r); }
+typedef short s16x4 __attribute__((ext_vector_type(4)));
+__device__ __forceinline__ bf16x8 tr_pair(const LAS unsigned char* p, int off2) {
+    const s16x4 lo = __builtin_bit_cast(s16x4, __builtin_amdgcn_ds_read_tr16_b64_v4i16((LAS s16x4*)p)), hi = __builtin_bit_cast(s16x4, __builtin_amdgcn_ds_read_tr16_b64_v4i16((LAS s16x4*)(p + off2)));
+    return (bf16x8){lo[0], lo[1], lo[2], lo[3], hi[0], hi[1], hi[2], hi[3]};
+}
+constexpr int VS = 80;
+__device__ __forceinline__ void ret_state_phase(LAS unsigned char* lds, const Args& a, int blk, int nblk) {
+    const int tid = opaque_tid(), lane = tid & 63, wid = __builtin_amdgcn_readfirstlane(tid >> 6), c = lane & 15, g = lane >> 4, q = (lane >> 2) & 3, p = lane & 3;
+    LAS unsigned char* Tk = lds; LAS unsigned char* Tv = lds + TILE_B;
+    unsigned char* wsp = opq(a.ws); const GAS bf16* rk = (const GAS bf16*)(wsp + WS_D + D_RK); const GAS bf16* rv = (const GAS bf16*)(wsp + WS_D + D_RV);
+    GAS bf16* St = (GAS bf16*)((unsigned char*)opq(a.out) + O_ST);
+    for (int it = blk; it < 256; it += nblk) {
+        const int eb = it & 3, h = (it >> 2) & 3, b = it >> 4;
+        const float l2g = log2f(1.0f - exp2f(-5.0f - (float)h)), gC = exp2f(128.f * l2g);
+        float dec[4];
+#pragma unroll
+        for (int i = 0; i < 4; ++i) dec[i] = exp2f((float)(127 - ((tid >> 4) + 32 * i)) * l2g);
+        const GAS bf16* kbase = rk + ((size_t)b * SEQ) * 512 + h * 128 + (tid & 15) * 8; const GAS bf16* vbase = rv + ((size_t)b * SEQ + (tid >> 2)) * 512 + h * 128 + eb * 32 + (tid & 3) * 8;
+        v4u kr[4], vr;
+#define RS_LOAD(n_) do { _Pragma("unroll") for (int i = 0; i < 4; ++i) kr[i] = *(const GAS v4u*)(kbase + (size_t)((n_) * 128 + (tid >> 4) + 32 * i) * 512); vr = *(const GAS v4u*)(vbase + (size_t)(n_) * 128 * 512); } while (0)
+        RS_LOAD(0);
+        f32x4 st0 = (f32x4){0.f, 0.f, 0.f, 0.f}, st1 = st0;
+        const LAS unsigned char* ap = Tk + (8 * g + q) * TS + (16 * wid + 4 * p) * 2; const LAS unsigned char* bp = Tv + (8 * g + q) * VS + (4 * p) * 2;
+        for (int n = 0; n < 15; ++n) {
+            __syncthreads();
+#pragma unroll
+            for (int i = 0; i < 4; ++i) { v4u o;
+#pragma unroll
+                for (int w2 = 0; w2 < 4; ++w2) { const unsigned x = kr[i][w2]; o[w2] = cvtpk_c(__uint_as_float(x << 16) * dec[i], __uint_as_float(x & 0xffff0000u) * dec[i]); }
+                *(LAS v4u*)(Tk + ((tid >> 4) + 32 * i) * TS + (tid & 15) * 16) = o; }
+            *(LAS v4u*)(Tv + (tid >> 2) * VS + (tid & 3) * 16) = vr;
+            if (n + 1 < 15) RS_LOAD(n + 1);
+            __syncthreads();
+            f32x4 a0 = (f32x4){0.f, 0.f, 0.f, 0.f}, a1 = a0;
+#pragma unroll
+            for (int ks = 0; ks < 4; ++ks) { const bf16x8 af = tr_pair(ap + ks * 32 * TS, 4 * TS), b0 = tr_pair(bp + ks * 32 * VS, 4 * VS), b1 = tr_pair(bp + ks * 32 * VS + 32, 4 * VS);
+                a0 = __builtin_amdgcn_mfma_f32_16x16x32_bf16(af, b0, a0, 0, 0, 0); a1 = __builtin_amdgcn_mfma_f32_16x16x32_bf16(af, b1, a1, 0, 0, 0); }
+            st0 = st0 * gC + a0; st1 = st1 * gC + a1;
+            GAS bf16* so = St + ((size_t)(b * 4 + h) * 15 + n) * 16384 + (size_t)(eb * 32 + c) * 128 + 16 * wid + 4 * g;
+            v2u o0, o1; o0.x = cvtpk_c(st0[0], st0[1]); o0.y = cvtpk_c(st0[2], st0[3]); o1.x = cvtpk_c(st1[0], st1[1]); o1.y = cvtpk_c(st1[2], st1[3]);
+            *(GAS v2u*)so = o0; *(GAS v2u*)(so + 16 * 128) = o1;
+        }
+#undef RS_LOAD
         __syncthreads();
-        f32x16 acc[2]; acc[0] = f32x16{}; acc[1] = f32x16{};
-        mm128(acc, Tv, Tk, wr, wc, r32, hi);
-        float* o = kvT + (size_t)it * 16384;
-#pragma unroll
-        for (int ct = 0; ct < 2; ++ct)
-#pragma unroll
-            for (int r = 0; r < 16; ++r) o[(32 * wr + crow(r, hi)) * 128 + 64 * wc + 32 * ct + r32] = acc[ct][r];
-        __syncthreads();
-    }
-}
-__device__ __forceinline__ void ret_out_phase(LAS unsigned char* lds, const Args& a, int blk, int nblk) {
-    const int tid = opaque_tid(), lane = tid & 63, wid = __builtin_amdgcn_readfirstlane(tid >> 6), r32 = lane & 31, hi = lane >> 5, wr = wid >> 1, wc = wid & 1;
-    LAS unsigned char* Tq = lds; LAS unsigned char* Tk = lds + TILE_B; LAS unsigned char* Tv = lds + 2 * TILE_B; LAS unsigned char* Tst = lds + 3 * TILE_B;
+    }
+}
+__device__ __forceinline__ void ret_out_phase(LAS unsigned char* lds, const Args& a, int layer, int blk, int nblk) {
+    const int tid = opaque_tid(), lane = tid & 63, wid = __builtin_amdgcn_readfirstlane(tid >> 6), r32 = lane & 31, hi = lane >> 5, ib = wid & 3, eh = wid >> 2;
+    const int gq = lane >> 4, q = (lane >> 2) & 3, p = lane & 3;
+    LAS unsigned char* Tk = lds; LAS unsigned char* Tv = lds + TILE_B; LAS unsigned char* Tst = lds + 2 * TILE_B; LAS float* Ex = (LAS float*)(lds + 3 * TILE_B);
     LAS float* Of = (LAS float*)lds;
-    unsigned char* D = a.ws + WS_D; const bf16* rq = (const bf16*)(D + D_RQ); const bf16* rk = (const bf16*)(D + D_RK); const bf16* rv = (const bf16*)(D + D_RV); const bf16* rg = (const bf16*)(D + D_RG);
-    const float* kvT = (const float*)((const unsigned char*)a.out + O_KV); bf16* mix = (bf16*)(a.ws + WS_B); const float* gain = (const float*)a.in[3] + a.layer * 512;
+    unsigned char* wsp = opq(a.ws); unsigned char* D = wsp + WS_D; const GAS bf16* rq = (const GAS bf16*)(D + D_RQ); const GAS bf16* rk = (const GAS bf16*)(D + D_RK); const GAS bf16* rv = (const GAS bf16*)(D + D_RV); const GAS bf16* rg = (const GAS bf16*)(D + D_RG);
+    const GAS bf16* St = (const GAS bf16*)((const unsigned char*)opq(a.out) + O_ST); GAS bf16* mix = (GAS bf16*)(wsp + WS_B); const GAS float* gain = (const GAS float*)a.in[3] + layer * 512;
     for (int it = blk; it < 1024; it += nblk) {
         const int n = it & 15, h = (it >> 4) & 3, b = it >> 6;
         const float l2g = log2f(1.0f - exp2f(-5.0f - (float)h));
         const size_t row0 = (size_t)b * SEQ + n * 128;
-        tile_load_nat(Tq, rq + row0 * 512 + h * 128, 512, tid);
-        tile_load_nat(Tk, rk + row0 * 512 + h * 128, 512, tid);
-        tile_load_tr<false>(Tv, rv + row0 * 512 + h * 128, 512, tid, 1.f);
+        bf16x8 qf[8];
+#pragma unroll
+        for (int s = 0; s < 8; ++s) qf[s] = *(const GAS bf16x8*)(rq + (row0 + 32 * ib + r32) * 512 + h * 128 + 16 * s + 8 * hi);
+#pragma unroll
+        for (int i = 0; i < 4; ++i) { const int row = (tid >> 4) + 32 * i, ch = tid & 15;
+            *(LAS v4u*)(Tk + row * TS + ch * 16) = *(const GAS v4u*)(rk + (row0 + row) * 512 + h * 128 + ch * 8);
+            *(LAS v4u*)(Tv + row * TS + ch * 16) = *(const GAS v4u*)(rv + (row0 + row) * 512 + h * 128 + ch * 8);
+            if (n > 0) *(LAS v4u*)(Tst + row * TS + ch * 16) = *(const GAS v4u*)(St + ((size_t)(b * 4 + h) * 15 + (n - 1)) * 16384 + row * 128 + ch * 8); }
+        __syncthreads();
+        f32x16 oT[2]; oT[0] = f32x16{}; oT[1] = f32x16{};
         if (n > 0) {
-            f32x4 s[8];
-#pragma unroll
-            for (int k = 0; k < 8; ++k) s[k] = (f32x4){0.f, 0.f, 0.f, 0.f};
-            for (int m = 0; m < n; ++m) { const float w = exp2f((float)(128 * (n - 1 - m)) * l2g); const f32x4* src = (const f32x4*)(kvT + (size_t)((it & ~15) + m) * 16384) + tid;
-#pragma unroll
-                for (int k = 0; k < 8; ++k) s[k] += src[512 * k] * w; }
-#pragma unroll
-            for (int k = 0; k < 8; ++k) { const int idx = tid + 512 * k, e = idx >> 5, d4 = idx & 31; v2u o; o.x = pk2(s[k][0], s[k][1]); o.y = pk2(s[k][2], s[k][3]); *(LAS v2u*)(Tst + e * TS + d4 * 8) = o; }
-        }
+#pragma unroll
+            for (int eb = 0; eb < 2; ++eb) { const LAS unsigned char* sp = Tst + (64 * eh + 32 * eb + r32) * TS + hi * 16;
+#pragma unroll
+                for (int s = 0; s < 8; ++s) oT[eb] = __builtin_amdgcn_mfma_f32_32x32x16_bf16(*(const LAS bf16x8*)(sp + s * 32), qf[s], oT[eb], 0, 0, 0); }
+            const float dq = __builtin_amdgcn_exp2f((float)(32 * ib + r32 + 1) * l2g);
+            oT[0] = oT[0] * dq; oT[1] = oT[1] * dq;
+        }
+        for (int jb = 0; jb <= ib; ++jb) {
+            f32x16 X = f32x16{}; const LAS unsigned char* kp = Tk + (32 * jb + r32) * TS + hi * 16;
+#pragma unroll
+            for (int s = 0; s < 8; ++s) X = __builtin_amdgcn_mfma_f32_32x32x16_bf16(*(const LAS bf16x8*)(kp + s * 32), qf[s], X, 0, 0, 0);
+            const int dij = 32 * (ib - jb) + r32 - 4 * hi;
+#pragma unroll
+            for (int r = 0; r < 16; ++r) { const int d = dij - ((r & 3) + 8 * (r >> 2)); X[r] = d >= 0 ? X[r] * __builtin_amdgcn_exp2f((float)d * l2g) : 0.f; }
+            v4u x0, x1; x0.x = cvtpk_c(X[0], X[1]); x0.y = cvtpk_c(X[2], X[3]); x0.z = cvtpk_c(X[4], X[5]); x0.w = cvtpk_c(X[6], X[7]);
+            x1.x = cvtpk_c(X[8], X[9]); x1.y = cvtpk_c(X[10], X[11]); x1.z = cvtpk_c(X[12], X[13]); x1.w = cvtpk_c(X[14], X[15]);
+            const bf16x8 xs0 = __builtin_bit_cast(bf16x8, x0), xs1 = __builtin_bit_cast(bf16x8, x1);
+            const LAS unsigned char* vp = Tv + (32 * jb + 4 * (gq >> 1) + q) * TS + (64 * eh + 16 * (gq & 1) + 4 * p) * 2;
+#pragma unroll
+            for (int eb = 0; eb < 2; ++eb) {
+                oT[eb] = __builtin_amdgcn_mfma_f32_32x32x16_bf16(tr_pair(vp + eb * 64, 8 * TS), xs0, oT[eb], 0, 0, 0);
+                oT[eb] = __builtin_amdgcn_mfma_f32_32x32x16_bf16(tr_pair(vp + eb * 64 + 16 * TS, 8 * TS), xs1, oT[eb], 0, 0, 0); }
+        }
+        float s1 = 0.f;
+#pragma unroll
+        for (int r = 0; r < 16; ++r) s1 += oT[0][r] + oT[1][r];
+        { auto rr = __builtin_amdgcn_permlane32_swap(__float_as_uint(s1), __float_as_uint(s1), false, false); s1 = __uint_as_float(rr[0]) + __uint_as_float(rr[1]); }
+        if (hi == 0) Ex[eh * 128 + 32 * ib + r32] = s1;
         __syncthreads();
-        f32x16 acc[2]; acc[0] = f32x16{}; acc[1] = f32x16{};
-        mm128(acc, Tq, Tk, wr, wc, r32, hi);
+        const float mean = (Ex[32 * ib + r32] + Ex[128 + 32 * ib + r32]) * (1.f / 128.f);
+        float s2 = 0.f;
+#pragma unroll
+        for (int r = 0; r < 16; ++r) { oT[0][r] -= mean; oT[1][r] -= mean; s2 += oT[0][r] * oT[0][r] + oT[1][r] * oT[1][r]; }
+        { auto rr = __builtin_amdgcn_permlane32_swap(__float_as_uint(s2), __float_as_uint(s2), false, false); s2 = __uint_as_float(rr[0]) + __uint_as_float(rr[1]); }
+        if (hi == 0) Ex[256 + eh * 128 + 32 * ib + r32] = s2;
         __syncthreads();
-#pragma unroll
-        for (int ct = 0; ct < 2; ++ct)
-#pragma unroll
-            for (int r = 0; r < 16; ++r) { const int i = 32 * wr + crow(r, hi), j = 64 * wc + 32 * ct + r32;
-                const float p = i >= j ? acc[ct][r] * exp2f((float)(i - j) * l2g) : 0.f;
-                *(LAS unsigned short*)(Tk + i * TS + j * 2) = (unsigned short)f2bf(p); }
+        const float rstd = 1.0f / sqrtf((Ex[256 + 32 * ib + r32] + Ex[384 + 32 * ib + r32]) * (1.f / 128.f) + LN_EPS);
+#pragma unroll
+        for (int eb = 0; eb < 2; ++eb)
+#pragma unroll
+            for (int u = 0; u < 4; ++u) { const int e0 = 64 * eh + 32 * eb + 8 * u + 4 * hi; const f32x4 gv = *(const GAS f32x4*)(gain + h * 128 + e0);
+                f32x4 y; y[0] = oT[eb][4 * u] * rstd * gv[0]; y[1] = oT[eb][4 * u + 1] * rstd * gv[1]; y[2] = oT[eb][4 * u + 2] * rstd * gv[2]; y[3] = oT[eb][4 * u + 3] * rstd * gv[3];
+                *(LAS f32x4*)(Of + (32 * ib + r32) * 132 + e0) = y; }
         __syncthreads();
-        acc[0] = f32x16{}; acc[1] = f32x16{};
-        if (n > 0) {
-            mm128(acc, Tq, Tst, wr, wc, r32, hi);
-#pragma unroll
-            for (int r = 0; r < 16; ++r) { const float dq = exp2f((float)(32 * wr + crow(r, hi) + 1) * l2g); acc[0][r] *= dq; acc[1][r] *= dq; }
-        }
-        mm128(acc, Tk, Tv, wr, wc, r32, hi);
+        {
+            const int row = tid >> 2, pt = tid & 3; const GAS bf16* gp = rg + (row0 + row) * 512 + h * 128 + 32 * pt; GAS bf16* mp = mix + (row0 + row) * 1024 + h * 128 + 32 * pt;
+#pragma unroll
+            for (int k = 0; k < 4; ++k) { const v4u gg = *(const GAS v4u*)(gp + 8 * k); const f32x4 y0 = *(const LAS f32x4*)(Of + row * 132 + 32 * pt + 8 * k), y1 = *(const LAS f32x4*)(Of + row * 132 + 32 * pt + 8 * k + 4);
+                v4u o; o.x = cvtpk_c(y0[0] * __uint_as_float(gg.x << 16), y0[1] * __uint_as_float(gg.x & 0xffff0000u)); o.y = cvtpk_c(y0[2] * __uint_as_float(gg.y << 16), y0[3] * __uint_as_float(gg.y & 0xffff0000u));
+                o.z = cvtpk_c(y1[0] * __uint_as_float(gg.z << 16), y1[1] * __uint_as_float(gg.z & 0xffff0000u)); o.w = cvtpk_c(y1[2] * __uint_as_float(gg.w << 16), y1[3] * __uint_as_float(gg.w & 0xffff0000u));
+                *(GAS v4u*)(mp + 8 * k) = o; }
+        }
         __syncthreads();
-#pragma unroll
-        for (int ct = 0; ct < 2; ++ct)
-#pragma unroll
-            for (int r = 0; r < 16; ++r) Of[(32 * wr + crow(r, hi)) * 132 + 64 * wc + 32 * ct + r32] = acc[ct][r];
-        __syncthreads();
-        const float g0 = gain[h * 128 + 2 * lane], g1 = gain[h * 128 + 2 * lane + 1];
-#pragma unroll 4
-        for (int rr = 0; rr < 16; ++rr) { const int row = 16 * wid + rr;
-            const float v0 = Of[row * 132 + 2 * lane], v1 = Of[row * 132 + 2 * lane + 1];
-            const float mean = wave_sum(v0 + v1) * (1.f / 128.f); const float d0 = v0 - mean, d1 = v1 - mean;
-            const float rs = 1.0f / sqrtf(wave_sum(d0 * d0 + d1 * d1) * (1.f / 128.f) + LN_EPS);
-            const unsigned gg = *(const unsigned*)(rg + (row0 + row) * 512 + h * 128 + 2 * lane);
-            *(unsigned*)(mix + (row0 + row) * 1024 + h * 128 + 2 * lane) = pk2(d0 * rs * g0 * bf2f((unsigned short)(gg & 0xffffu)), d1 * rs * g1 * bf2f((unsigned short)(gg >> 16))); }
-        __syncthreads();
     }
 }
 constexpr int SROW = 2052;
+__device__ __forceinline__ float unkey(unsigned k) { const unsigned u = (k & 0x80000000u) ? (k & 0x7fffffffu) : ~k; return __builtin_bit_cast(float, u); }
+__device__ __forceinline__ unsigned wave_max_u32(unsigned v) {
+#pragma unroll
+    for (int o = 1; o < 64; o <<= 1) { const unsigned x = (unsigned)__shfl_xor((int)v, o); v = x > v ? x : v; }
+    return v;
+}
+__device__ __forceinline__ void idx_group(LAS float* Sc, int gi, const bf16x8 (&kf)[4][2], const bf16x8 (&qf)[8][2], const float (&wv)[8], int c, int g) {
+#pragma unroll
+    for (int tt = 0; tt < 4; ++tt) {
+        float s4[4] = {0.f, 0.f, 0.f, 0.f};
+#pragma unroll
+        for (int h = 0; h < 8; ++h) { f32x4 ac = __builtin_amdgcn_mfma_f32_16x16x32_bf16(kf[tt][0], qf[h][0], (f32x4){0.f, 0.f, 0.f, 0.f}, 0, 0, 0);
+            ac = __builtin_amdgcn_mfma_f32_16x16x32_bf16(kf[tt][1], qf[h][1], ac, 0, 0, 0);
+#pragma unroll
+            for (int r = 0; r < 4; ++r) { const float av = ac[r]; const int xi = __float_as_int(av); const float rl = __int_as_float(xi > 0 ? xi : 0);
+                asm("v_fmac_f32 %0, %1, %2" : "+v"(s4[r]) : "v"(wv[h]), "v"(rl)); } }
+        *(LAS f32x4*)(Sc + c * SROW + gi * 64 + tt * 16 + 4 * g) = (f32x4){s4[0] + 0.0f, s4[1] + 0.0f, s4[2] + 0.0f, s4[3] + 0.0f};
+    }
+}
+template <int SEL> __device__ __forceinline__ int wlane(int val, int old) { asm volatile("s_nop 3\n\tv_writelane_b32 %0, %1, %2" : "+v"(old) : "s"(val), "n"(SEL)); return old; }
+__device__ __forceinline__ int wave_sum_i32(int v) {
+    v += __builtin_amdgcn_update_dpp(0, v, 0x111, 0xf, 0xf, true);
+    v += __builtin_amdgcn_update_dpp(0, v, 0x112, 0xf, 0xf, true);
+    v += __builtin_amdgcn_update_dpp(0, v, 0x114, 0xf, 0xf, true);
+    v += __builtin_amdgcn_update_dpp(0, v, 0x118, 0xf, 0xf, true);
+    return __builtin_amdgcn_readlane(v, 15) + __builtin_amdgcn_readlane(v, 31) + __builtin_amdgcn_readlane(v, 47) + __builtin_amdgcn_readlane(v, 63);
+}
+__device__ __forceinline__ int count_ge(const unsigned (&key)[32], unsigned cand, int imax) {
+    int c0 = 0, c1 = 0;
+#pragma unroll
+    for (int gq = 0; gq < 4; ++gq) if (imax > 8 * gq) {
+#pragma unroll
+        for (int i = 0; i < 8; i += 2) { c0 += (key[8 * gq + i] >= cand) ? 1 : 0; c1 += (key[8 * gq + i + 1] >= cand) ? 1 : 0; }
+#pragma unroll
+        for (int i = 0; i < 8; i += 2) { } }
+    return wave_sum_i32(c0 + c1);
+}
 __device__ __forceinline__ void idx_phase(LAS unsigned char* lds, const Args& a, int blk, int nblk) {
     const int tid = opaque_tid(), lane = tid & 63, wid = __builtin_amdgcn_readfirstlane(tid >> 6), c = lane & 15, g = lane >> 4;
     LAS float* Sc = (LAS float*)lds;
-    unsigned char* D = a.ws + WS_D; const bf16* iq = (const bf16*)(D + D_IQ); const bf16* ik = (const bf16*)(D + D_IK); const float* iw = (const float*)(D + D_IW);
-    u64* mask = (u64*)((unsigned char*)a.out + O_MASK);
+    unsigned char* D = opq(a.ws) + WS_D; const GAS bf16* iq = (const GAS bf16*)(D + D_IQ); const GAS bf16* ik = (const GAS bf16*)(D + D_IK); const GAS float* iw = (const GAS float*)(D + D_IW);
+    GAS u64* mask = (GAS u64*)((unsigned char*)opq(a.out) + O_MASK);
+#define IDX_LOADK(dst, gi_) do { const GAS bf16* kp_ = ik + ((size_t)b * SEQ + (gi_) * 64 + c) * 64 + g * 8; \
+        _Pragma("unroll") for (int tt_ = 0; tt_ < 4; ++tt_) { dst[tt_][0] = *(const GAS bf16x8*)(kp_ + tt_ * 1024); dst[tt_][1] = *(const GAS bf16x8*)(kp_ + tt_ * 1024 + 32); } } while (0)
     for (int it = blk; it < BATCH * 64; it += nblk) {
-        const int b = it >> 6, qb = it & 63;
+        const int b = (it >> 2) & 15, qb = 16 * (it >> 8) + 4 * ((it >> 6) & 3) + (it & 3);
         for (int half = 0; half < 2; ++half) {
-            const int q0 = qb * 32 + half * 16, ntile = q0 / 16 + 1;
-            {
+            const int q0 = qb * 32 + half * 16, ngroup = q0 / 64 + 1;
+            for (int rep_s = 0; rep_s < ((PROBE_DUP == 12) ? 2 : 1); ++rep_s) {
                 const size_t rowq = (size_t)b * SEQ + q0 + c;
                 bf16x8 qf[8][2];
 #pragma unroll
-                for (int h = 0; h < 8; ++h) { qf[h][0] = *(const bf16x8*)(iq + rowq * 512 + h * 64 + g * 8); qf[h][1] = *(const bf16x8*)(iq + rowq * 512 + h * 64 + 32 + g * 8); }
-                const f32x4 w0 = *(const f32x4*)(iw + rowq * 8), w1 = *(const f32x4*)(iw + rowq * 8 + 4);
+                for (int h = 0; h < 8; ++h) { qf[h][0] = *(const GAS bf16x8*)(iq + rowq * 512 + h * 64 + g * 8); qf[h][1] = *(const GAS bf16x8*)(iq + rowq * 512 + h * 64 + 32 + g * 8); }
+                const f32x4 w0 = *(const GAS f32x4*)(iw + rowq * 8), w1 = *(const GAS f32x4*)(iw + rowq * 8 + 4);
                 const float wv[8] = {w0[0], w0[1], w0[2], w0[3], w1[0], w1[1], w1[2], w1[3]};
-                for (int kt = wid; kt < ntile; kt += 8) {
-                    const size_t krow = (size_t)b * SEQ + kt * 16 + c;
-                    const bf16x8 kf0 = *(const bf16x8*)(ik + krow * 64 + g * 8), kf1 = *(const bf16x8*)(ik + krow * 64 + 32 + g * 8);
-                    f32x4 sc = (f32x4){0.f, 0.f, 0.f, 0.f};
-#pragma unroll
-                    for (int h = 0; h < 8; ++h) { f32x4 ac = __builtin_amdgcn_mfma_f32_16x16x32_bf16(kf0, qf[h][0], (f32x4){0.f, 0.f, 0.f, 0.f}, 0, 0, 0);
-                        ac = __builtin_amdgcn_mfma_f32_16x16x32_bf16(kf1, qf[h][1], ac, 0, 0, 0);
-#pragma unroll
-                        for (int r = 0; r < 4; ++r) sc[r] = fmaf(wv[h], fmaxf(ac[r], 0.f), sc[r]); }
-#pragma unroll
-                    for (int r = 0; r < 4; ++r) sc[r] += 0.0f;
-                    *(LAS f32x4*)(Sc + c * SROW + kt * 16 + 4 * g) = sc;
+                bf16x8 kA[4][2], kB[4][2];
+                int gi = wid;
+                if (gi < ngroup) IDX_LOADK(kA, gi);
+                for (; gi < ngroup; gi += 16) {
+                    if (gi + 8 < ngroup) IDX_LOADK(kB, gi + 8);
+                    idx_group(Sc, gi, kA, qf, wv, c, g);
+                    if (gi + 16 < ngroup) IDX_LOADK(kA, gi + 16);
+                    if (gi + 8 < ngroup) idx_group(Sc, gi + 8, kB, qf, wv, c, g);
                 }
             }
             __syncthreads();
+            for (int rep_u = 0; rep_u < ((PROBE_DUP == 13) ? 2 : 1); ++rep_u)
             for (int u = 0; u < 2; ++u) {
-                const int cq = 2 * wid + u, t = q0 + cq;
-                unsigned key[32];
-#pragma unroll
-                for (int i = 0; i < 32; ++i) { const int idx = 64 * i + lane; key[i] = 0u; if (idx <= t) key[i] = okey(Sc[cq * SROW + idx]); }
-                u64 myw = 0ull;
+                const int cq = 2 * wid + u, t = q0 + cq, imax = t / 64 + 1;
+                int mlo = 0, mhi = 0;
                 if (t < TOPK) {
-#pragma unroll
-                    for (int i = 0; i < 32; ++i) { const u64 w = __ballot(64 * i + lane <= t); if (lane == i) myw = w; }
+#define IDX_W0(i) do { const u64 w = __ballot(64 * (i) + lane <= t); mlo = wlane<(i)>((int)(unsigned)w, mlo); mhi = wlane<(i)>((int)(unsigned)(w >> 32), mhi); } while (0)
+                    IDX_W0(0); IDX_W0(1); IDX_W0(2); IDX_W0(3);
+#undef IDX_W0
                 } else {
-                    const int imax = t / 64 + 1;
-                    unsigned thr = 0u;
-                    for (int bit = 31; bit >= 0; --bit) { const unsigned cand = thr | (1u << bit); int cnt = 0;
-#pragma unroll
-                        for (int gq = 0; gq < 4; ++gq) if (imax > 8 * gq) {
-#pragma unroll
-                            for (int i = 8 * gq; i < 8 * gq + 8; ++i) cnt += __popcll(__ballot(key[i] >= cand)); }
-                        if (cnt >= TOPK) thr = cand; }
-                    int cgt = 0;
-#pragma unroll
-                    for (int i = 0; i < 32; ++i) cgt += __popcll(__ballot(key[i] > thr));
-                    const int need = TOPK - cgt; int eqc = 0;
-#pragma unroll
-                    for (int i = 0; i < 32; ++i) { const bool eq = key[i] == thr; const u64 em = __ballot(eq);
-                        const int rank = eqc + (int)__builtin_amdgcn_mbcnt_hi((unsigned)(em >> 32), __builtin_amdgcn_mbcnt_lo((unsigned)em, 0u));
-                        const u64 w = __ballot(key[i] > thr || (eq && rank < need)); eqc += __popcll(em); if (lane == i) myw = w; }
+                    unsigned key[32]; unsigned kmx = 0u, kmn = 0xffffffffu;
+                    for (int rep_k = 0; rep_k < ((PROBE_DUP == 14) ? 2 : 1); ++rep_k) {
+#pragma unroll
+                    for (int gq = 0; gq < 4; ++gq) {
+#pragma unroll
+                        for (int i = 8 * gq; i < 8 * gq + 8; ++i) key[i] = 0u;
+                        if (imax > 8 * gq) {
+                            float sv[8];
+#pragma unroll
+                            for (int i = 0; i < 8; ++i) sv[i] = Sc[cq * SROW + 64 * (8 * gq + i) + lane];
+#pragma unroll
+                            for (int i = 0; i < 8; ++i) { const unsigned k = (64 * (8 * gq + i) + lane <= t) ? okey(sv[i]) : 0u; key[8 * gq + i] = k; kmx = k > kmx ? k : kmx; const unsigned kk = k ? k : 0xffffffffu; kmn = kk < kmn ? kk : kmn; } } }
+                    }
+                    for (int rep_r = 0; rep_r < ((PROBE_DUP == 18) ? 2 : 1); ++rep_r) { kmx = wave_max_u32(kmx); kmn = ~wave_max_u32(~kmn); }
+                    unsigned lo, hi, thr; int clo, chi, need;
+                    for (int rep_b = 0; rep_b < ((PROBE_DUP == 15) ? 2 : 1); ++rep_b) { lo = (unsigned)__builtin_amdgcn_readfirstlane((int)kmn); hi = (unsigned)__builtin_amdgcn_readfirstlane((int)kmx) + 1u; clo = t + 1; chi = 0; asm volatile("" : "+s"(lo), "+s"(hi));
+                    for (int step = 0;; ++step) {
+                        if (hi - lo <= 1u) { thr = lo; need = TOPK - chi; break; }
+                        const float lv = unkey(lo), hv = unkey(hi);
+                        const float fr = (step & 1) ? 0.5f : ((float)(clo - TOPK) + 0.5f) / (float)(clo - chi);
+                        unsigned mid = okey(lv + (hv - lv) * fr); mid = mid <= lo ? lo + 1u : (mid >= hi ? hi - 1u : mid);
+                        int cnt = count_ge(key, mid, imax);
+                        if (PROBE_DUP == 20) { unsigned m2 = (unsigned)__builtin_amdgcn_readfirstlane((int)(mid ^ 0u)); asm volatile("" : "+s"(m2)); const int c2 = count_ge(key, m2, imax); cnt = c2 < cnt ? c2 : cnt; }
+                        if (cnt == TOPK) { thr = mid - 1u; need = 0; break; }
+                        if (cnt > TOPK) { lo = mid; clo = cnt; } else { hi = mid; chi = cnt; }
+                    }
+                    }
+                    if (PROBE_DUP == 19) { int dummy = 0;
+#pragma unroll 1
+                        for (int k = 0; k < 8; ++k) { unsigned cd = (unsigned)__builtin_amdgcn_readfirstlane((int)(thr + (unsigned)k)); dummy += count_ge(key, cd, imax); }
+                        asm volatile("" :: "v"(dummy)); }
+                    for (int rep_m = 0; rep_m < ((PROBE_DUP == 16) ? 2 : 1); ++rep_m) {
+                    if (need == 0) {
+#define IDX_W1(i) do { const u64 w = __ballot(key[i] > thr); mlo = wlane<(i)>((int)(unsigned)w, mlo); mhi = wlane<(i)>((int)(unsigned)(w >> 32), mhi); } while (0)
+#define IDX_W8(b_) do { IDX_W1((b_) + 0); IDX_W1((b_) + 1); IDX_W1((b_) + 2); IDX_W1((b_) + 3); IDX_W1((b_) + 4); IDX_W1((b_) + 5); IDX_W1((b_) + 6); IDX_W1((b_) + 7); } while (0)
+                        IDX_W8(0); if (imax > 8) IDX_W8(8); if (imax > 16) IDX_W8(16); if (imax > 24) IDX_W8(24);
+#undef IDX_W8
+#undef IDX_W1
+                    } else {
+                    int eqc = 0;
+#define IDX_W1(i) do { const u64 em = __ballot(key[i] == thr); \
+                            const int rank = eqc + (int)__builtin_amdgcn_mbcnt_hi((unsigned)(em >> 32), __builtin_amdgcn_mbcnt_lo((unsigned)em, 0u)); \
+                            const int selv = (int)(key[i] > thr) | ((int)(key[i] == thr) & (int)(rank < need)); \
+                            const u64 w = __ballot(selv != 0); eqc += __popcll(em); mlo = wlane<(i)>((int)(unsigned)w, mlo); mhi = wlane<(i)>((int)(unsigned)(w >> 32), mhi); } while (0)
+#define IDX_W8(b_) do { IDX_W1((b_) + 0); IDX_W1((b_) + 1); IDX_W1((b_) + 2); IDX_W1((b_) + 3); IDX_W1((b_) + 4); IDX_W1((b_) + 5); IDX_W1((b_) + 6); IDX_W1((b_) + 7); } while (0)
+                    IDX_W8(0); if (imax > 8) IDX_W8(8); if (imax > 16) IDX_W8(16); if (imax > 24) IDX_W8(24);
+                    }
+#undef IDX_W8
+#undef IDX_W1
+                    }
                 }
-                if (lane < 32) mask[((size_t)b * 32 + lane) * SEQ + t] = myw;
+                for (int rep_w = 0; rep_w < ((PROBE_DUP == 17) ? 2 : 1); ++rep_w) { if (lane < 32) mask[((size_t)b * 32 + lane) * SEQ + t] = ((u64)(unsigned)mhi << 32) | (u64)(unsigned)mlo; asm volatile("" ::: "memory"); }
             }
             __syncthreads();
         }
     }
+#undef IDX_LOADK
 }
 
 namespace att {
@@ -703,23 +821,23 @@
 #undef SWRITE_H
 #undef KSWZ
 #undef SBAR
-__device__ __forceinline__ BlockRef make_ref(const Args& a, int bh, int qb) {
-    unsigned char* Dp = a.ws + WS_D; BlockRef r; const int b = bh >> 2, h = bh & 3; const size_t hb = (size_t)bh * SEQ;
+__device__ __forceinline__ BlockRef make_ref(unsigned char* wsp, float* outp, int bh, int qb) {
+    unsigned char* Dp = wsp + WS_D; BlockRef r; const int b = bh >> 2, h = bh & 3; const size_t hb = (size_t)bh * SEQ;
     r.Q = (const bf16*)(Dp + D_AQ) + (hb + (size_t)qb * QB) * D; r.K = (const bf16*)(Dp + D_AK) + hb * D; r.V = (const bf16*)(Dp + D_AV) + hb * D;
-    r.O = (bf16*)(a.ws + WS_B) + ((size_t)b * SEQ + (size_t)qb * QB) * LDO + 512 + h * 128;
-    r.Mk = (const u64*)((const unsigned char*)a.out + O_MASK) + (size_t)b * 32 * SEQ + qb * QB; r.P0 = qb * QB;
+    r.O = (bf16*)(wsp + WS_B) + ((size_t)b * SEQ + (size_t)qb * QB) * LDO + 512 + h * 128;
+    r.Mk = (const u64*)((const unsigned char*)outp + O_MASK) + (size_t)b * 32 * SEQ + qb * QB; r.P0 = qb * QB;
     return r;
 }
 __device__ __forceinline__ void phase(unsigned char* lds_generic, const Args& a, int blk, int nblk) {
-    char* lds = (char*)lds_generic;
+    char* lds = (char*)lds_generic; unsigned char* wsp = opq(a.ws); float* outp = opq(a.out);
     constexpr int NITEM = BATCH * 4 * 4;
     int L = blk; if (L >= NITEM) return;
-    int pass = 0; BlockRef cur = make_ref(a, L >> 2, L & 3);
+    int pass = 0; BlockRef cur = make_ref(wsp, outp, L >> 2, L & 3);
     Seam S; prime(cur, lds, S);
     for (;;) {
         const bool more_pass = pass == 0, more_item = L + nblk < NITEM, last = !more_pass && !more_item;
         int Ln = L, passn = pass + 1; if (!more_pass) { passn = 0; Ln = more_item ? L + nblk : L; }
-        const int x = Ln & 3; const BlockRef nxt = last ? cur : make_ref(a, Ln >> 2, passn ? 7 - x : x);
+        const int x = Ln & 3; const BlockRef nxt = last ? cur : make_ref(wsp, outp, Ln >> 2, passn ? 7 - x : x);
         block(cur, nxt, lds, S);
         if (last) break;
         cur = nxt; pass = passn; L = Ln;
@@ -777,9 +895,9 @@
 __global__ void __launch_bounds__(512, 2) k_fast(Args a) {
     extern __shared__ __attribute__((aligned(16))) unsigned char lds[];
     LAS unsigned char* L = (LAS unsigned char*)lds;
-    if (a.ph_lo == 20) ret_kv_phase(L, a, blockIdx.x, gridDim.x);
+    if (a.ph_lo == 20) ret_state_phase(L, a, blockIdx.x, gridDim.x);
     else if (a.ph_lo == 21) idx_phase(L, a, blockIdx.x, gridDim.x);
-    else if (a.ph_lo == 30) ret_out_phase(L, a, blockIdx.x, gridDim.x);
+    else if (a.ph_lo == 30) ret_out_phase(L, a, a.layer, blockIdx.x, gridDim.x);
     else att::phase(lds, a, blockIdx.x, gridDim.x);
 }
 __device__ __forceinline__ float block_sum128(float v, float* red) {
@@ -877,63 +995,155 @@
 }
 
 
+typedef GAS unsigned gu32;
+#define RLX_AGENT __ATOMIC_RELAXED, __HIP_MEMORY_SCOPE_AGENT
+#define XB_TMO      128
+#define XB_XCNT(j)  (256  + 64 * (j))
+#define XB_XSUB(j)  (1280 + 64 * (j))
+#define XB_XGEN(j)  (2304 + 64 * (j))
+#define XB_TOP      3328
+#define XB_TOPGEN   3392
+#define XCD_BAR_WORDS 3456
+#define XB_SPIN_CAP (1u << 18)
+
+__device__ __forceinline__ unsigned xb_ld(unsigned* p)              { return __hip_atomic_load(p, __ATOMIC_RELAXED, __HIP_MEMORY_SCOPE_AGENT); }
+__device__ __forceinline__ unsigned xb_add(unsigned* p, unsigned v) { return __hip_atomic_fetch_add(p, v, __ATOMIC_RELAXED, __HIP_MEMORY_SCOPE_AGENT); }
+__device__ __forceinline__ unsigned xb_xcc_id() { return (unsigned)__builtin_amdgcn_s_getreg((3 << 11) | 20) & 0xFu; }
+#define XB_SPIN(cond, bar) do { unsigned _sp = 0; while (cond) { __builtin_amdgcn_s_sleep(1); \
+    if ((++_sp & 255u) == 0u) { if (xb_ld(&(bar)[XB_TMO])) break; if (_sp > XB_SPIN_CAP) { atomicAdd(&(bar)[XB_TMO], 1u); break; } } } } while (0)
+
+struct XcdBarrier {
+    unsigned* bar; unsigned x;
+    volatile LAS unsigned* st;
+};
+
+__device__ __forceinline__ XcdBarrier xcd_barrier_post(unsigned* bar, volatile LAS unsigned* st) {
+    XcdBarrier b; b.bar = bar; b.x = xb_xcc_id(); b.st = st;
+    if (threadIdx.x == 0) (void)xb_add(&bar[XB_XCNT(b.x)], 1u);
+    return b;
+}
+__device__ __forceinline__ void xcd_barrier_complete(unsigned* bar, unsigned x, unsigned& nloc, unsigned& nx) {
+    const unsigned G = gridDim.x * gridDim.y * gridDim.z;
+    unsigned sum, cnt, mine, sp = 0u;
+    for (;;) {
+        sum = 0u; cnt = 0u; mine = 0u;
+#pragma unroll
+        for (unsigned j = 0; j < 16; ++j) { const unsigned c = xb_ld(&bar[XB_XCNT(j)]); sum += c; cnt += (c > 0u) ? 1u : 0u; mine = (j == x) ? c : mine; }
+        if (sum == G) break;
+        __builtin_amdgcn_s_sleep(1);
+        if ((++sp & 255u) == 0u) { if (xb_ld(&bar[XB_TMO])) break; if (sp > XB_SPIN_CAP) { atomicAdd(&bar[XB_TMO], 1u); break; } }
+    }
+    nloc = mine > 0u ? mine : 1u; nx = cnt > 0u ? cnt : 1u;
+}
+
+__device__ __forceinline__ void xcd_barrier(const XcdBarrier& b) {
+    asm volatile("s_waitcnt vmcnt(0)" ::: "memory");
+    __syncthreads();
+    if (threadIdx.x == 0) {
+        unsigned* bar = b.bar;
+        __builtin_amdgcn_s_waitcnt(0);
+        unsigned nloc = b.st[0], nx = b.st[1];
+        if (nloc == 0u) { xcd_barrier_complete(bar, b.x, nloc, nx); b.st[0] = nloc; b.st[1] = nx; }
+        const unsigned old = xb_add(&bar[XB_XSUB(b.x)], 1u);
+        const unsigned gen = old / nloc;
+        if (old + 1u == (gen + 1u) * nloc) {
+            __builtin_amdgcn_fence(__ATOMIC_RELEASE, "agent");
+            asm volatile("s_waitcnt vmcnt(0)" ::: "memory");
+            const unsigned og = xb_add(&bar[XB_TOP], 1u);
+            const unsigned tg = og / nx;
+            if (og + 1u == (tg + 1u) * nx) xb_add(&bar[XB_TOPGEN], 1u);
+            else XB_SPIN(xb_ld(&bar[XB_TOPGEN]) == tg, bar);
+            __builtin_amdgcn_fence(__ATOMIC_ACQUIRE, "agent");
+            xb_add(&bar[XB_XGEN(b.x)], 1u);
+            asm volatile("s_waitcnt vmcnt(0)" ::: "memory");
+        } else {
+            XB_SPIN(xb_ld(&bar[XB_XGEN(b.x)]) == gen, bar);
+            __builtin_amdgcn_fence(__ATOMIC_ACQUIRE, "agent");
+            asm volatile("s_waitcnt vmcnt(0)" ::: "memory");
+        }
+    }
+    __syncthreads();
+}
+
 #ifndef MEGA
 #define MEGA 1
 #endif
-__global__ void __launch_bounds__(512, 2) k_mega(Args a0) {
+#ifndef PROBE_DUP
+#define PROBE_DUP 0
+#endif
+#define REP(k) for (int rep_ = 0; rep_ < ((PROBE_DUP == (k)) ? 2 : 1); ++rep_)
+__global__ void __launch_bounds__(512, 2) k_mega(const Args a) {
     extern __shared__ __attribute__((aligned(16))) unsigned char lds[];
     LAS unsigned char* L = (LAS unsigned char*)lds; PG8_LAS unsigned char* LG = (PG8_LAS unsigned char*)lds;
     cg::grid_group grid = cg::this_grid();
     const int blk = blockIdx.x, G = gridDim.x;
 #define TIDS() const int tid = opaque_tid(), lane = tid & 63, wave = __builtin_amdgcn_readfirstlane(tid >> 6), gw = blk * 8 + wave, ngw = G * 8; (void)lane; (void)gw; (void)ngw
-#define BAR() grid.sync()
-    Args a = a0; a.layer = 0;
-    unsigned char* ws = a.ws; unsigned char* D = ws + WS_D;
-    { TIDS(); convert_weights(a, 0, gw, ngw, (LAS float*)(L + wave * 8448), lane); convert_x_and_rope(a, blk * 512 + tid, G * 512); }
+    {   volatile LAS unsigned* MISC = (volatile LAS unsigned*)(L + LDS_BYTES - 128);
+        if (threadIdx.x < 32) MISC[threadIdx.x] = 0u;
+        __syncthreads();
+        (void)xcd_barrier_post((unsigned*)(a.ws + WS_CTL), MISC + 8); }
+#define BAR() do { XcdBarrier bb_; bb_.bar = (unsigned*)(opq(a.ws) + WS_CTL); bb_.x = xb_xcc_id(); bb_.st = (volatile LAS unsigned*)(L + LDS_BYTES - 128) + 8; xcd_barrier(bb_); } while (0)
+    REP(7) { TIDS(); convert_weights(a, 0, gw, ngw, (LAS float*)(L + wave * 8448), lane); convert_x_and_rope(a, blk * 512 + tid, G * 512); }
+    grid.sync();
     BAR();
     for (int layer = 0; layer < DEPTH; ++layer) {
-        a.layer = layer;
-        const float* xres = layer == 0 ? (const float*)a.in[0] : (const float*)(ws + WS_C);
-        pg8::StaticOrder S;
+        REP(1) {
+            unsigned char* ws = opq(a.ws); pg8::StaticOrder S;
+            pg8::Gemm g{(const bf16*)(ws + WS_B), (const bf16*)(ws + WS_WIN), M, IN_POS, DM}; S.init(M, IN_POS, G, blk);
+            pg8::EpiProj E{ws + WS_D, (const float*)(ws + WS_R128), (const float*)(ws + WS_R64)};
+            pg8::gemm_phase<pg8::EpiProj, pg8::StaticOrder, true, true>(LG, g, S, E);
+            BAR();
+        }
+        REP(2) { ret_state_phase(L, a, blk, G); idx_phase(L, a, blk, G); BAR(); }
+#if PROBE_DUP == 8
+        ret_state_phase(L, a, blk, G); BAR();
+#endif
+#if PROBE_DUP == 9
+        idx_phase(L, a, blk, G); BAR();
+#endif
+        REP(3) { att::phase(lds, a, blk, G); ret_out_phase(L, a, layer, blk, G); BAR(); }
+#if PROBE_DUP == 10
+        att::phase(lds, a, blk, G); BAR();
+#endif
+#if PROBE_DUP == 11
+        ret_out_phase(L, a, layer, blk, G); BAR();
+#endif
+        REP(4) {
+            unsigned char* ws = opq(a.ws); pg8::StaticOrder S;
+            const float* xres = layer == 0 ? (const float*)a.in[0] : (const float*)(ws + WS_C);
+            pg8::Gemm g{(const bf16*)(ws + WS_B), (const bf16*)(ws + WS_WOUT), M, DM, DM}; S.init(M, DM, G, blk);
+            pg8::EpiRes E{xres, opq(a.out), DN_ALPHA};
+            pg8::gemm_phase<pg8::EpiRes, pg8::StaticOrder, true, true>(LG, g, S, E);
+            BAR();
+        }
+        { TIDS(); float* o = opq(a.out); ln_rows(o, (const float*)a.in[5] + layer * DM, (const float*)a.in[6] + layer * DM, o, (bf16*)(opq(a.ws) + WS_D + D_X1B), gw, ngw, lane); }
+        BAR();
+        REP(5) {
+            unsigned char* ws = opq(a.ws); pg8::StaticOrder S;
+            pg8::Gemm g{(const bf16*)(ws + WS_D + D_X1B), (const bf16*)(ws + WS_WGU), M, 2 * FFN, DM}; S.init(M, 2 * FFN, G, blk);
+            pg8::EpiSwiGLU E{(bf16*)(ws + WS_D + D_H)};
+            pg8::gemm_phase<pg8::EpiSwiGLU, pg8::StaticOrder, true, true>(LG, g, S, E);
+            BAR();
+        }
         {
-            pg8::Gemm g{(const bf16*)(ws + WS_B), (const bf16*)(ws + WS_WIN), M, IN_POS, DM}; S.init(M, IN_POS, G, blk);
-            pg8::EpiProj E{D, (const float*)(ws + WS_R128), (const float*)(ws + WS_R64)};
-            pg8::gemm_phase<pg8::EpiProj, pg8::StaticOrder, true, true>(LG, g, S, E);
-        }
-        BAR();
-        ret_kv_phase(L, a, blk, G); idx_phase(L, a, blk, G);
-        BAR();
-        att::phase(lds, a, blk, G); ret_out_phase(L, a, blk, G);
-        BAR();
-        {
-            pg8::Gemm g{(const bf16*)(ws + WS_B), (const bf16*)(ws + WS_WOUT), M, DM, DM}; S.init(M, DM, G, blk);
-            pg8::EpiRes E{xres, a.out, DN_ALPHA};
-            pg8::gemm_phase<pg8::EpiRes, pg8::StaticOrder, true, true>(LG, g, S, E);
-        }
-        BAR();
-        { TIDS(); ln_rows(a.out, (const float*)a.in[5] + layer * DM, (const float*)a.in[6] + layer * DM, a.out, (bf16*)(D + D_X1B), gw, ngw, lane); }
-        BAR();
-        {
-            pg8::Gemm g{(const bf16*)(D + D_X1B), (const bf16*)(ws + WS_WGU), M, 2 * FFN, DM}; S.init(M, 2 * FFN, G, blk);
-            pg8::EpiSwiGLU E{(bf16*)(D + D_H)};
-            pg8::gemm_phase<pg8::EpiSwiGLU, pg8::StaticOrder, true, true>(LG, g, S, E);
-        }
-        BAR();
-        {
-            pg8::Gemm g{(const bf16*)(D + D_H), (const bf16*)(ws + WS_WDN), M, DM, FFN}; S.init(M, DM, G, blk);
-            pg8::EpiRes E{a.out, a.out, DN_ALPHA};
+            unsigned char* ws = opq(a.ws); pg8::StaticOrder S; float* o = opq(a.out);
+            pg8::Gemm g{(const bf16*)(ws + WS_D + D_H), (const bf16*)(ws + WS_WDN), M, DM, FFN}; S.init(M, DM, G, blk);
+            pg8::EpiRes E{o, o, DN_ALPHA};
             pg8::gemm_phase<pg8::EpiRes, pg8::StaticOrder, true, true>(LG, g, S, E);
         }
         BAR();
         if (layer + 1 < DEPTH) {
-            TIDS(); ln_rows(a.out, (const float*)a.in[9] + layer * DM, (const float*)a.in[10] + layer * DM, (float*)(ws + WS_C), (bf16*)(ws + WS_B), gw, ngw, lane);
+            TIDS(); unsigned char* ws = opq(a.ws);
+            ln_rows(opq(a.out), (const float*)a.in[9] + layer * DM, (const float*)a.in[10] + layer * DM, (float*)(ws + WS_C), (bf16*)(ws + WS_B), gw, ngw, lane);
             convert_weights(a, layer + 1, gw, ngw, (LAS float*)(L + wave * 8448), lane);
             BAR();
         } else {
-            TIDS(); ln_rows(a.out, (const float*)a.in[9] + layer * DM, (const float*)a.in[10] + layer * DM, a.out, nullptr, gw, ngw, lane);
+            TIDS(); float* o = opq(a.out);
+            ln_rows(o, (const float*)a.in[9] + layer * DM, (const float*)a.in[10] + layer * DM, o, nullptr, gw, ngw, lane);
         }
     }
 #undef BAR
+#undef TIDS
 }
 
 extern "C" void kernel_launch(void* const* d_in, const int* in_sizes, int n_in, void* d_out, int out_size, void* d_ws, size_t ws_size, hipStream_t stream) {
@@ -953,6 +1163,7 @@
         grid = cus * 1;
         if (grid <= 0) grid = 256;
     }
+    (void)hipMemsetAsync((unsigned char*)d_ws + WS_CTL, 0, 65536, stream);
     { void* args[] = {&a}; const hipError_t e = hipLaunchCooperativeKernel((void*)k_mega, dim3(grid), dim3(512), args, LDS_BYTES, stream);
       if (e != hipSuccess) fprintf(stderr, "kernel_launch: cooperative launch failed: %s (grid %d)\n", hipGetErrorString(e), grid); }
     return;
```

Result: faster. 3.350 ms (-18.2%).
